# Optimization experiments

Hardware: AMD Instinct MI355X
Metric: run time of the kernel (lower is better)

## Reference

```python
"""Hybrid decoder layer with parallel head groups (Hymba-style integration).

One layer computes, on residual x (BATCH, SEQ, D_MODEL):
  x <- x + 1/2 * SwiGLU_1(RMSNorm(x))                       (macaron half-step FFN)
  h  = RMSNorm(x); z = h @ W_in                             (single combined input projection)
       z columns = [MLA group | RWKV-7 group]
  o_mla  = multi-head latent attention (low-rank q/kv, decoupled rotary key, QK-norm), causal
  o_rwkv = RWKV-7 time mixing (data-dependent decay, generalised delta-rule state), causal
  x <- x + concat(o_mla, o_rwkv) @ W_out                    (single output projection)
  x <- x + 1/2 * SwiGLU_2(RMSNorm(x))                       (macaron half-step FFN)
  x <- x + sigmoid(RMSNorm(x) @ W_gate) * (p[i] @ W_ple)    (per-layer input embedding)
Inputs: x (BATCH, SEQ, D_MODEL) f32, p (DEPTH, BATCH, SEQ, 256) f32, per-layer weights stacked
over a leading DEPTH axis. Output: (BATCH, SEQ, D_MODEL).
"""
import math
import jax, jax.numpy as jnp
from jax import lax

D_MODEL = 2048
BATCH = 2
SEQ = 4096
DEPTH = 1

PLE_DIM = 256
D_FF = 5632
EPS = 1e-6
MLA_HEADS = 8
QK_NOPE = 128
QK_ROPE = 64
QK_HEAD = QK_NOPE + QK_ROPE
V_HEAD = 128
Q_LORA = 512
KV_LORA = 256
ROPE_BASE = 10000.0
Q_BLOCK = 128
MLA_OUT = MLA_HEADS * V_HEAD
MLA_IN = Q_LORA + KV_LORA + QK_ROPE
RWKV_HEAD = 64
RWKV_HEADS = 16
RWKV_DIM = RWKV_HEADS * RWKV_HEAD
DECAY_LORA = 64
AAA_LORA = 64
GATE_LORA = 128
GN_EPS = 64e-5
RWKV_IN = 3 * RWKV_DIM + DECAY_LORA + AAA_LORA + GATE_LORA
D_MIX = MLA_OUT + RWKV_DIM
D_IN = MLA_IN + RWKV_IN


def rmsnorm(x, g, eps=EPS):
    xf = x.astype(jnp.float32)
    y = xf * lax.rsqrt(jnp.mean(xf * xf, axis=-1, keepdims=True) + eps)
    return (y * g.astype(jnp.float32)).astype(x.dtype)


def swiglu(h, w_gate, w_up, w_down):
    return (jax.nn.silu(h @ w_gate) * (h @ w_up)) @ w_down


def rope_tables(seq_len, dtype):
    inv_freq = 1.0 / (ROPE_BASE ** (jnp.arange(0, QK_ROPE, 2, dtype=jnp.float32) / QK_ROPE))
    ang = jnp.arange(seq_len, dtype=jnp.float32)[:, None] * inv_freq[None, :]
    return jnp.cos(ang)[:, None, :].astype(dtype), jnp.sin(ang)[:, None, :].astype(dtype)


def apply_rope(x, cos, sin):
    x1, x2 = jnp.split(x, 2, axis=-1)
    return jnp.concatenate([x1 * cos - x2 * sin, x2 * cos + x1 * sin], axis=-1)


def mla_group(z_mla, q_a_norm, w_q_b, kv_a_norm, w_kv_b, q_norm, k_norm):
    B, S, _ = z_mla.shape
    q_lat = z_mla[..., :Q_LORA]
    kv_lat = z_mla[..., Q_LORA:Q_LORA + KV_LORA]
    k_pe = z_mla[..., Q_LORA + KV_LORA:]
    q = (rmsnorm(q_lat, q_a_norm) @ w_q_b).reshape(B, S, MLA_HEADS, QK_HEAD)
    kv = (rmsnorm(kv_lat, kv_a_norm) @ w_kv_b).reshape(B, S, MLA_HEADS, QK_NOPE + V_HEAD)
    k_nope, v = kv[..., :QK_NOPE], kv[..., QK_NOPE:]
    k_pe = jnp.broadcast_to(k_pe[:, :, None, :], (B, S, MLA_HEADS, QK_ROPE))
    k = jnp.concatenate([k_nope, k_pe], axis=-1)
    q = rmsnorm(q, q_norm)
    k = rmsnorm(k, k_norm)
    cos, sin = rope_tables(S, q.dtype)
    q = jnp.concatenate([q[..., :QK_NOPE], apply_rope(q[..., QK_NOPE:], cos, sin)], axis=-1)
    k = jnp.concatenate([k[..., :QK_NOPE], apply_rope(k[..., QK_NOPE:], cos, sin)], axis=-1)
    q = q * (1.0 / math.sqrt(QK_HEAD))

    n_blk = S // Q_BLOCK
    qb = q.reshape(B, n_blk, Q_BLOCK, MLA_HEADS, QK_HEAD).transpose(1, 0, 2, 3, 4)
    k_pos = jnp.arange(S)

    def attend(args):
        q_i, blk = args
        s = jnp.einsum('bqhd,bkhd->bhqk', q_i, k).astype(jnp.float32)
        q_pos = blk * Q_BLOCK + jnp.arange(Q_BLOCK)
        causal = k_pos[None, :] <= q_pos[:, None]
        s = jnp.where(causal[None, None], s, -1e30)
        pr = jax.nn.softmax(s, axis=-1).astype(v.dtype)
        return jnp.einsum('bhqk,bkhd->bqhd', pr, v)

    o = lax.map(attend, (qb, jnp.arange(n_blk)))
    return o.transpose(1, 0, 2, 3, 4).reshape(B, S, MLA_OUT)


def rwkv7_group(z_rwkv, mu_shift, w0, w_w2, a0, w_a2, w_g2, k_k, k_a, r_k, ln_x_w, ln_x_b):
    B, S, _ = z_rwkv.shape
    H, N = RWKV_HEADS, RWKV_HEAD
    prev = jnp.pad(z_rwkv, ((0, 0), (1, 0), (0, 0)))[:, :-1]
    zs = z_rwkv + (prev - z_rwkv) * mu_shift
    o1, o2, o3 = RWKV_DIM, 2 * RWKV_DIM, 3 * RWKV_DIM
    o4, o5 = o3 + DECAY_LORA, o3 + DECAY_LORA + AAA_LORA
    r, k, v = zs[..., :o1], zs[..., o1:o2], zs[..., o2:o3]
    w_lo, a_lo, g_lo = zs[..., o3:o4], zs[..., o4:o5], zs[..., o5:]
    w = -jax.nn.softplus(-(w0 + jnp.tanh(w_lo) @ w_w2)) - 0.5
    decay = jnp.exp(-jnp.exp(w.astype(jnp.float32)))
    a = jax.nn.sigmoid(a0 + a_lo @ w_a2)
    g = jax.nn.sigmoid(g_lo) @ w_g2
    kk = (k * k_k).reshape(B, S, H, N).astype(jnp.float32)
    kk = kk / jnp.maximum(jnp.sqrt(jnp.sum(kk * kk, axis=-1, keepdims=True)), 1e-12)
    k = k * (1.0 + (a - 1.0) * k_a)

    def heads(t):
        return t.reshape(B, S, H, N).astype(jnp.float32)

    r_h, k_h, v_h, a_h, w_h = heads(r), heads(k), heads(v), heads(a), heads(decay)

    def step(state, inp):
        r_t, w_t, k_t, v_t, kk_t, a_t = inp
        sa = jnp.einsum('bhvk,bhk->bhv', state, -kk_t)
        state = (state * w_t[:, :, None, :]
                 + sa[..., None] * (kk_t * a_t)[:, :, None, :]
                 + v_t[..., None] * k_t[:, :, None, :])
        return state, jnp.einsum('bhvk,bhk->bhv', state, r_t)

    seq_first = lambda t: jnp.swapaxes(t, 0, 1)
    init = jnp.zeros((B, H, N, N), jnp.float32)
    _, o = lax.scan(step, init, tuple(seq_first(t) for t in (r_h, w_h, k_h, v_h, kk, a_h)))
    o = seq_first(o)
    mu = jnp.mean(o, axis=-1, keepdims=True)
    var = jnp.mean(jnp.square(o - mu), axis=-1, keepdims=True)
    o = (o - mu) * lax.rsqrt(var + GN_EPS)
    o = o * ln_x_w.reshape(H, N).astype(jnp.float32) + ln_x_b.reshape(H, N).astype(jnp.float32)
    bonus = jnp.sum(r_h * k_h * r_k.astype(jnp.float32), axis=-1, keepdims=True) * v_h
    o = (o + bonus).reshape(B, S, RWKV_DIM).astype(z_rwkv.dtype)
    return o * g


def setup_inputs(seed: int = 0) -> dict:
    key = jax.random.key(seed)
    ks = jax.random.split(key, 40)
    f32 = jnp.float32

    def dense(k, shape, fan_in, scale=1.0):
        return jax.random.normal(k, shape, f32) * (scale * fan_in ** -0.5)

    def gain(k, n):
        return 1.0 + 0.02 * jax.random.normal(k, (DEPTH, n), f32)

    L = DEPTH
    return {
        "x": jax.random.normal(ks[0], (BATCH, SEQ, D_MODEL), f32),
        "p": jax.random.normal(ks[1], (DEPTH, BATCH, SEQ, PLE_DIM), f32),
        "norm_ffn1": gain(ks[2], D_MODEL),
        "w1_gate": dense(ks[3], (L, D_MODEL, D_FF), D_MODEL),
        "w1_up": dense(ks[4], (L, D_MODEL, D_FF), D_MODEL),
        "w1_down": dense(ks[5], (L, D_FF, D_MODEL), D_FF),
        "norm_mix": gain(ks[6], D_MODEL),
        "w_in": dense(ks[7], (L, D_MODEL, D_IN), D_MODEL),
        "q_a_norm": gain(ks[8], Q_LORA),
        "w_q_b": dense(ks[9], (L, Q_LORA, MLA_HEADS * QK_HEAD), Q_LORA),
        "kv_a_norm": gain(ks[10], KV_LORA),
        "w_kv_b": dense(ks[11], (L, KV_LORA, MLA_HEADS * (QK_NOPE + V_HEAD)), KV_LORA),
        "q_norm": gain(ks[12], QK_HEAD),
        "k_norm": gain(ks[13], QK_HEAD),
        "mu_shift": jax.random.uniform(ks[14], (L, RWKV_IN), f32),
        "w0": jax.random.normal(ks[15], (L, RWKV_DIM), f32),
        "w_w2": dense(ks[16], (L, DECAY_LORA, RWKV_DIM), DECAY_LORA, 0.5),
        "a0": 0.1 * jax.random.normal(ks[17], (L, RWKV_DIM), f32),
        "w_a2": dense(ks[18], (L, AAA_LORA, RWKV_DIM), AAA_LORA),
        "w_g2": dense(ks[19], (L, GATE_LORA, RWKV_DIM), GATE_LORA),
        "k_k": 0.85 + 0.05 * jax.random.normal(ks[20], (L, RWKV_DIM), f32),
        "k_a": 1.0 + 0.05 * jax.random.normal(ks[21], (L, RWKV_DIM), f32),
        "r_k": 0.1 * jax.random.normal(ks[22], (L, RWKV_HEADS, RWKV_HEAD), f32),
        "ln_x_w": gain(ks[23], RWKV_DIM),
        "ln_x_b": 0.02 * jax.random.normal(ks[24], (L, RWKV_DIM), f32),
        "w_out": dense(ks[25], (L, D_MIX, D_MODEL), D_MIX),
        "norm_ffn2": gain(ks[26], D_MODEL),
        "w2_gate": dense(ks[27], (L, D_MODEL, D_FF), D_MODEL),
        "w2_up": dense(ks[28], (L, D_MODEL, D_FF), D_MODEL),
        "w2_down": dense(ks[29], (L, D_FF, D_MODEL), D_FF),
        "norm_ple": gain(ks[30], D_MODEL),
        "w_ple_gate": dense(ks[31], (L, D_MODEL, D_MODEL), D_MODEL),
        "w_ple_proj": dense(ks[32], (L, PLE_DIM, D_MODEL), PLE_DIM),
    }


def reference(x, p, norm_ffn1, w1_gate, w1_up, w1_down, norm_mix, w_in, q_a_norm, w_q_b,
              kv_a_norm, w_kv_b, q_norm, k_norm, mu_shift, w0, w_w2, a0, w_a2, w_g2, k_k, k_a,
              r_k, ln_x_w, ln_x_b, w_out, norm_ffn2, w2_gate, w2_up, w2_down, norm_ple,
              w_ple_gate, w_ple_proj):
    for i in range(DEPTH):
        x = x + 0.5 * swiglu(rmsnorm(x, norm_ffn1[i]), w1_gate[i], w1_up[i], w1_down[i])
        h = rmsnorm(x, norm_mix[i])
        z = h @ w_in[i]
        o_mla = mla_group(z[..., :MLA_IN], q_a_norm[i], w_q_b[i], kv_a_norm[i], w_kv_b[i],
                          q_norm[i], k_norm[i])
        o_rwkv = rwkv7_group(z[..., MLA_IN:], mu_shift[i], w0[i], w_w2[i], a0[i], w_a2[i],
                             w_g2[i], k_k[i], k_a[i], r_k[i], ln_x_w[i], ln_x_b[i])
        x = x + jnp.concatenate([o_mla, o_rwkv], axis=-1) @ w_out[i]
        x = x + 0.5 * swiglu(rmsnorm(x, norm_ffn2[i]), w2_gate[i], w2_up[i], w2_down[i])
        gate = jax.nn.sigmoid(rmsnorm(x, norm_ple[i]) @ w_ple_gate[i])
        x = x + gate * (p[i] @ w_ple_proj[i])
    return x
```

## Files before the change

### kernel.hip

```cpp
#include <hip/hip_runtime.h>
#include <cstdio>
#include <cstdint>
namespace pg8 {
#define PG8_LAS __attribute__((address_space(3)))
typedef unsigned short bf16_t;
typedef short bf16x8 __attribute__((ext_vector_type(8)));
typedef float f32x4 __attribute__((ext_vector_type(4)));
typedef unsigned u32x4 __attribute__((ext_vector_type(4)));
typedef unsigned u32x2 __attribute__((ext_vector_type(2)));
constexpr int BM = 256, BK = 64, HALF = 128, HTB = HALF * BK * 2  , STAGE_BYTES = 8 * HTB, NXCD = 8, WGM = 8;

__host__ __device__ __forceinline__ int lds_byte(int r, int c) { const int st = (r >> 4) * 2 + (c >> 5), rr = r & 15, cc = c & 31, ob = rr * 64 + cc * 2; return st * 1024 + (ob ^ (((ob >> 9) & 1) << 5)); }
__host__ __device__ __forceinline__ void stage_rc(int b, int& R, int& C) { const int st = b / 1024, sb = b % 1024, swz = sb ^ (((sb >> 9) & 1) << 5); R = (st >> 1) * 16 + swz / 64; C = (st & 1) * 32 + (swz % 64) / 2; }
__host__ __device__ __forceinline__ int perm32(int rho) { const int n = rho >> 4, i = rho & 15; return 8 * (i >> 2) + 4 * n + (i & 3); }

struct Unit { int pm, pn; };
struct Gemm { const bf16_t* A; const bf16_t* Bt; int M, N, K; int ld; size_t kofs; };

struct StaticOrder {
    int nM, nN, nwg, G, c;
    __host__ __device__ void init(int M, int N, int G_, int c_) { nM = M / BM; nN = N / BM; nwg = nM * nN; G = G_; c = c_; }
    __host__ __device__ bool next(int i, Unit& u) const {
        const long L = (long)i * G + c; if (L >= nwg) return false;
        int wgid = (int)L; { const int q = nwg / NXCD, r = nwg % NXCD, xcd = wgid % NXCD, off = wgid / NXCD; wgid = (xcd < r ? xcd * (q + 1) : r * (q + 1) + (xcd - r) * q) + off; }
        const int nig = WGM * nN, gid = wgid / nig, fm = gid * WGM, gsz = (nM - fm) < WGM ? (nM - fm) : WGM;
        u.pm = fm + ((wgid % nig) % gsz); u.pn = (wgid % nig) / gsz; return true;
    }
    __device__ __forceinline__ void a_ready(const Unit&) const {}
    __device__ __forceinline__ void done(const Unit&) const {}
};


__device__ __forceinline__ unsigned cvt_pk_bf16(float lo, float hi) { unsigned r; asm volatile("v_cvt_pk_bf16_f32 %0, %1, %2" : "=v"(r) : "v"(lo), "v"(hi)); return r; }
__device__ __forceinline__ float fast_sigmoid(float x) { return __builtin_amdgcn_rcpf(1.0f + __builtin_amdgcn_exp2f(-1.4426950408889634f * x)); }

__device__ __forceinline__ float row_rstd(const float* ss, int row) { return ss ? __builtin_amdgcn_rsqf(ss[row] * (1.0f / 2048.0f) + 1e-6f) : 1.0f; }
__device__ __forceinline__ void pf_rows_lds(PG8_LAS unsigned char* slot, const float* ss, int rowbase, int lane) {
    if (ss) { const float* src = ss + rowbase + lane;
        __builtin_amdgcn_global_load_lds((const unsigned*)src, (PG8_LAS unsigned*)slot, 4, 0, 0);
        __builtin_amdgcn_global_load_lds((const unsigned*)(src + HALF), (PG8_LAS unsigned*)(slot + 256), 4, 0, 0); }
}
__device__ __forceinline__ void rstd8_lds(float (&rs8)[2][4], const PG8_LAS unsigned char* slot, const float* ss, int fr) {
    if (ss) {
#pragma unroll
        for (int ai = 0; ai < 2; ++ai)
#pragma unroll
            for (int m = 0; m < 4; ++m) rs8[ai][m] = *(const PG8_LAS float*)(slot + ai * 256 + (m * 16 + fr) * 4);
#pragma unroll
        for (int ai = 0; ai < 2; ++ai)
#pragma unroll
            for (int m = 0; m < 4; ++m) rs8[ai][m] = __builtin_amdgcn_rsqf(rs8[ai][m] * (1.0f / 2048.0f) + 1e-6f);
    } else {
#pragma unroll
        for (int ai = 0; ai < 2; ++ai)
#pragma unroll
            for (int m = 0; m < 4; ++m) rs8[ai][m] = 1.0f;
    }
}
__device__ __forceinline__ void load_rstd8(float (&rs8)[2][4], const float* ss, int row0) {
    if (ss) {
#pragma unroll
        for (int ai = 0; ai < 2; ++ai)
#pragma unroll
            for (int m = 0; m < 4; ++m) rs8[ai][m] = ss[row0 + ai * HALF + m * 16];
#pragma unroll
        for (int ai = 0; ai < 2; ++ai)
#pragma unroll
            for (int m = 0; m < 4; ++m) rs8[ai][m] = __builtin_amdgcn_rsqf(rs8[ai][m] * (1.0f / 2048.0f) + 1e-6f);
    } else {
#pragma unroll
        for (int ai = 0; ai < 2; ++ai)
#pragma unroll
            for (int m = 0; m < 4; ++m) rs8[ai][m] = 1.0f;
    }
}
struct EpiBf16 {
    static constexpr bool PERM = true, AFTER_DRAIN = false, PF = true;
    bf16_t* O; int ldc; const float* ss;
    __device__ __forceinline__ void prefetch(PG8_LAS unsigned char* slot, const Unit& u, int wr, int lane) const { pf_rows_lds(slot, ss, u.pm * BM + wr * 64, lane); }
    __device__ __forceinline__ void operator()(const f32x4 (&acc)[2][2][4][2], const Unit& u, int wr, int wc, int fr, int fq, const PG8_LAS unsigned char* slot) const {
        const int row0 = u.pm * BM + wr * 64 + fr, col0 = u.pn * BM + wc * 32 + 8 * fq;
        float rs8[2][4];
        rstd8_lds(rs8, slot, ss, fr);
#pragma unroll
        for (int ai = 0; ai < 2; ++ai)
#pragma unroll
            for (int m = 0; m < 4; ++m) { const int row = row0 + ai * HALF + m * 16; const float rs = rs8[ai][m]; bf16_t* rowp = O + (size_t)row * ldc + col0;
#pragma unroll
                for (int bj = 0; bj < 2; ++bj) { const f32x4 v0 = acc[ai][bj][m][0] * rs, v1 = acc[ai][bj][m][1] * rs;
                    u32x4 w; w.x = cvt_pk_bf16(v0[0], v0[1]); w.y = cvt_pk_bf16(v0[2], v0[3]); w.z = cvt_pk_bf16(v1[0], v1[1]); w.w = cvt_pk_bf16(v1[2], v1[3]);
                    *(u32x4*)(rowp + bj * HALF) = w; } }
    }
};
struct EpiSwiGLU {
    static constexpr bool PERM = true, AFTER_DRAIN = false, PF = true;
    bf16_t* O; int ldc; const float* ss;
    __device__ __forceinline__ void prefetch(PG8_LAS unsigned char* slot, const Unit& u, int wr, int lane) const { pf_rows_lds(slot, ss, u.pm * BM + wr * 64, lane); }
    __device__ __forceinline__ void operator()(const f32x4 (&acc)[2][2][4][2], const Unit& u, int wr, int wc, int fr, int fq, const PG8_LAS unsigned char* slot) const {
        const int row0 = u.pm * BM + wr * 64 + fr, hid0 = u.pn * 128 + wc * 16 + 4 * fq;
        float rs8[2][4];
        rstd8_lds(rs8, slot, ss, fr);
#pragma unroll
        for (int ai = 0; ai < 2; ++ai)
#pragma unroll
            for (int m = 0; m < 4; ++m) { const int row = row0 + ai * HALF + m * 16; const float rs = rs8[ai][m]; bf16_t* rowp = O + (size_t)row * ldc + hid0;
#pragma unroll
                for (int bj = 0; bj < 2; ++bj) { const f32x4 g = acc[ai][bj][m][0] * rs, up = acc[ai][bj][m][1] * rs; float o[4];
#pragma unroll
                    for (int e = 0; e < 4; ++e) o[e] = g[e] * up[e] * fast_sigmoid(g[e]);
                    u32x2 w; w.x = cvt_pk_bf16(o[0], o[1]); w.y = cvt_pk_bf16(o[2], o[3]);
                    *(u32x2*)(rowp + bj * 64) = w; } }
    }
};
__device__ __forceinline__ f32x4 bf4_to_f32(const u32x2 w) { f32x4 r; r[0] = __builtin_bit_cast(float, w.x << 16); r[1] = __builtin_bit_cast(float, w.x & 0xffff0000u); r[2] = __builtin_bit_cast(float, w.y << 16); r[3] = __builtin_bit_cast(float, w.y & 0xffff0000u); return r; }
template <bool RB>
struct EpiRes {
    static constexpr bool PERM = false, AFTER_DRAIN = false, PF = false;
    const float* resid; int ldc; float scale; bf16_t* xb; float* ss_out;
    __device__ __forceinline__ void operator()(const f32x4 (&acc)[2][2][4][2], const Unit& u, int wr, int wc, int fr, int fq) const {
        const int row0 = u.pm * BM + wr * 64 + fr, col0 = u.pn * BM + wc * 32 + 4 * fq;
        const float* const resid_ = resid; bf16_t* const xb_ = xb; float* const ss_ = ss_out; const float scale_ = scale; const int ldc_ = ldc;
        f32x4 rs[2][2][2]; u32x2 rb[2][2][2];
#pragma unroll
        for (int bj = 0; bj < 2; ++bj)
#pragma unroll
            for (int n = 0; n < 2; ++n) { const size_t o0 = (size_t)row0 * ldc_ + col0 + bj * HALF + n * 16;
                if constexpr (RB) rb[0][bj][n] = *(const u32x2*)(xb_ + o0); else rs[0][bj][n] = *(const f32x4*)(resid_ + o0); }
#pragma unroll
        for (int gi = 0; gi < 8; ++gi) { const int ai = gi >> 2, m = gi & 3; const int row = row0 + ai * HALF + m * 16; const size_t off = (size_t)row * ldc_ + col0;
            if (gi < 7) { const size_t offn = (size_t)(row0 + ((gi + 1) >> 2) * HALF + ((gi + 1) & 3) * 16) * ldc_ + col0;
#pragma unroll
                for (int bj = 0; bj < 2; ++bj)
#pragma unroll
                    for (int n = 0; n < 2; ++n) { if constexpr (RB) rb[(gi + 1) & 1][bj][n] = *(const u32x2*)(xb_ + offn + bj * HALF + n * 16); else rs[(gi + 1) & 1][bj][n] = *(const f32x4*)(resid_ + offn + bj * HALF + n * 16); } }
            float q = 0.f;
#pragma unroll
            for (int bj = 0; bj < 2; ++bj)
#pragma unroll
                for (int n = 0; n < 2; ++n) { f32x4 r; if constexpr (RB) r = bf4_to_f32(rb[gi & 1][bj][n]); else r = rs[gi & 1][bj][n];
                    const f32x4 o = r + acc[ai][bj][m][n] * scale_;
                    u32x2 w; w.x = cvt_pk_bf16(o[0], o[1]); w.y = cvt_pk_bf16(o[2], o[3]);
                    *(u32x2*)(xb_ + off + bj * HALF + n * 16) = w;
                    q += (o[0] * o[0] + o[1] * o[1]) + (o[2] * o[2] + o[3] * o[3]); }
            q += __shfl_xor(q, 16); q += __shfl_xor(q, 32);
            if (fq == 0) __hip_atomic_fetch_add((__attribute__((address_space(1))) float*)(ss_ + row), q, __ATOMIC_RELAXED, __HIP_MEMORY_SCOPE_AGENT);
            asm volatile("" ::: "memory"); }
    }
};
struct EpiKpe {
    static constexpr bool PERM = true, AFTER_DRAIN = false, PF = false;
    float* P; int Mrows; const float* ss;
    __device__ __forceinline__ void operator()(const f32x4 (&acc)[2][2][4][2], const Unit& u, int wr, int wc, int fr, int fq) const {
        if (wc >= 2) return;
        const int row0 = u.pm * BM + wr * 64 + fr, col0 = wc * 32 + 8 * fq;
#pragma unroll
        for (int ai = 0; ai < 2; ++ai)
#pragma unroll
            for (int m = 0; m < 4; ++m) { const int row = row0 + ai * HALF + m * 16; const float rs = row_rstd(ss, row); float* dst = P + ((size_t)u.pn * Mrows + row) * 64 + col0;
                *(f32x4*)dst = acc[ai][0][m][0] * rs; *(f32x4*)(dst + 4) = acc[ai][0][m][1] * rs; }
    }
};
struct EpiF32 {
    static constexpr bool PERM = false, AFTER_DRAIN = false, PF = false;
    float* C; int ldc;
    __device__ __forceinline__ void operator()(const f32x4 (&acc)[2][2][4][2], const Unit& u, int wr, int wc, int fr, int fq) const {
        const int row0 = u.pm * BM + wr * 64 + fr, col0 = u.pn * BM + wc * 32 + 4 * fq;
#pragma unroll
        for (int ai = 0; ai < 2; ++ai)
#pragma unroll
            for (int m = 0; m < 4; ++m) { float* rowp = C + (size_t)(row0 + ai * HALF + m * 16) * ldc + col0;
#pragma unroll
                for (int bj = 0; bj < 2; ++bj)
#pragma unroll
                    for (int n = 0; n < 2; ++n) *(f32x4*)(rowp + bj * HALF + n * 16) = acc[ai][bj][m][n]; }
    }
};
struct EpiBf16NP {
    static constexpr bool PERM = false, AFTER_DRAIN = false, PF = false;
    bf16_t* C; int ldc;
    __device__ __forceinline__ void operator()(const f32x4 (&acc)[2][2][4][2], const Unit& u, int wr, int wc, int fr, int fq) const {
        const int row0 = u.pm * BM + wr * 64 + fr, col0 = u.pn * BM + wc * 32 + 4 * fq;
#pragma unroll
        for (int ai = 0; ai < 2; ++ai)
#pragma unroll
            for (int m = 0; m < 4; ++m) { bf16_t* rowp = C + (size_t)(row0 + ai * HALF + m * 16) * ldc + col0;
#pragma unroll
                for (int bj = 0; bj < 2; ++bj)
#pragma unroll
                    for (int n = 0; n < 2; ++n) { const f32x4 v = acc[ai][bj][m][n]; u32x2 w; w.x = cvt_pk_bf16(v[0], v[1]); w.y = cvt_pk_bf16(v[2], v[3]); *(u32x2*)(rowp + bj * HALF + n * 16) = w; } }
    }
};
struct EpiPle {
    static constexpr bool PERM = false, AFTER_DRAIN = false, PF = false;
    const bf16_t* x; const bf16_t* P; float* out; int ldc; const float* ss;
    __device__ __forceinline__ void operator()(const f32x4 (&acc)[2][2][4][2], const Unit& u, int wr, int wc, int fr, int fq) const {
        const int row0 = u.pm * BM + wr * 64 + fr, col0 = u.pn * BM + wc * 32 + 4 * fq;
        const bf16_t* const x_ = x; const bf16_t* const P_ = P; float* const out_ = out; const int ldc_ = ldc;
        float rs8[2][4];
        load_rstd8(rs8, ss, row0);
        u32x2 xs[2][2], ps[2][2];
#pragma unroll
        for (int n = 0; n < 2; ++n) { xs[0][n] = *(const u32x2*)(x_ + (size_t)row0 * ldc_ + col0 + n * 16); ps[0][n] = *(const u32x2*)(P_ + (size_t)row0 * ldc_ + col0 + n * 16); }
#pragma unroll
        for (int st = 0; st < 16; ++st) { const int ai = st >> 3, m = (st >> 1) & 3, bj = st & 1; const size_t off = (size_t)(row0 + ai * HALF + m * 16) * ldc_ + col0 + bj * HALF; const float rsd = rs8[ai][m];
            if (st < 15) { const int s2 = st + 1; const size_t offn = (size_t)(row0 + (s2 >> 3) * HALF + ((s2 >> 1) & 3) * 16) * ldc_ + col0 + (s2 & 1) * HALF;
#pragma unroll
                for (int n = 0; n < 2; ++n) { xs[s2 & 1][n] = *(const u32x2*)(x_ + offn + n * 16); ps[s2 & 1][n] = *(const u32x2*)(P_ + offn + n * 16); } }
#pragma unroll
            for (int n = 0; n < 2; ++n) { const f32x4 xv = bf4_to_f32(xs[st & 1][n]), pv = bf4_to_f32(ps[st & 1][n]); f32x4 o;
#pragma unroll
                for (int e = 0; e < 4; ++e) o[e] = xv[e] + fast_sigmoid(acc[ai][bj][m][n][e] * rsd) * pv[e];
                *(f32x4*)(out_ + off + n * 16) = o; }
            asm volatile("" ::: "memory"); }
    }
};

template <class Epi, class Sched, bool ALIGN_EPI = false, bool SP2 = false>
__device__ __forceinline__ void gemm_phase(PG8_LAS unsigned char* lds, const Gemm g, const Sched S, const Epi E) {
    const int tid = threadIdx.x, wid = __builtin_amdgcn_readfirstlane(tid >> 6), lane = tid & 63, wr = wid >> 2, wc = wid & 3, fr = lane & 15, fq = lane >> 4;
    const int K = g.K, nt = K / BK, LD = g.ld ? g.ld : K;
    unsigned voffA[2], voffB[2];
#pragma unroll
    for (int i = 0; i < 2; ++i) { int R, C; stage_rc(tid * 16 + i * 8192, R, C); const int Rb = Epi::PERM ? ((R & ~31) + perm32(R & 31)) : R;
        voffA[i] = (unsigned)(R * LD + C) * 2u; voffB[i] = (unsigned)(Rb * LD + C) * 2u; }
    const size_t kstep = (size_t)(BK * 2);
    const size_t hstep = (size_t)HALF * LD * 2;
    const size_t tstep = 2 * hstep;
    const unsigned ldsw = (unsigned)wid * 1024u;
    const int aoff = lds_byte(wr * 64 + fr, fq * 8), boff = lds_byte(wc * 32 + fr, fq * 8);
#define PG8_SA(b, h) (((b) * 2 + (h)) * HTB)
#define PG8_SB(b, h) ((4 + (b) * 2 + (h)) * HTB)
#define PG8_STAGE(bufoff, gbase, voff) do { _Pragma("unroll") for (int _i = 0; _i < 2; ++_i) \
        __builtin_amdgcn_global_load_lds((const unsigned*)((const char*)(gbase) + (voff)[_i]), (PG8_LAS unsigned*)(lds + (bufoff) + ldsw + _i * 8192), 16, 0, 0); } while (0)
#define PG8_LDA(dst, b, h) do { _Pragma("unroll") for (int m = 0; m < 4; ++m) _Pragma("unroll") for (int k = 0; k < 2; ++k) dst[m][k] = *(const PG8_LAS bf16x8*)(lds + PG8_SA(b, h) + aoff + m * 2048 + k * 1024); } while (0)
#define PG8_LDB(dst, b, h) do { _Pragma("unroll") for (int n = 0; n < 2; ++n) _Pragma("unroll") for (int k = 0; k < 2; ++k) dst[n][k] = *(const PG8_LAS bf16x8*)(lds + PG8_SB(b, h) + boff + n * 2048 + k * 1024); } while (0)
#define PG8_MMA(ai, bj, At, Bt) do { __builtin_amdgcn_s_setprio(1); _Pragma("unroll") for (int m = 0; m < 4; ++m) _Pragma("unroll") for (int n = 0; n < 2; ++n) _Pragma("unroll") for (int k = 0; k < 2; ++k) \
        acc[ai][bj][m][n] = __builtin_amdgcn_mfma_f32_16x16x32_bf16(Bt[n][k], At[m][k], acc[ai][bj][m][n], 0, 0, 0); __builtin_amdgcn_s_setprio(0); } while (0)
#define PG8_WAIT_V(n) asm volatile("s_waitcnt vmcnt(" #n ")" ::: "memory")
#define PG8_WAIT_L(n) asm volatile("s_waitcnt lgkmcnt(" #n ")" ::: "memory")
#define PG8_BAR __builtin_amdgcn_s_barrier()
#define PG8_SCHED __builtin_amdgcn_sched_barrier(0)
    Unit cur, nxt; int ui = 0;
    if (!S.next(0, cur)) return;
    f32x4 acc[2][2][4][2];
#pragma unroll
    for (int a = 0; a < 2; ++a)
#pragma unroll
        for (int b = 0; b < 2; ++b)
#pragma unroll
            for (int m = 0; m < 4; ++m)
#pragma unroll
                for (int n = 0; n < 2; ++n) acc[a][b][m][n] = (f32x4){0.f, 0.f, 0.f, 0.f};
    bf16x8 At[4][2], B0[2][2], B1[2][2];
    const size_t bstep = g.kofs ? g.kofs : tstep;
    const char* cA = (const char*)g.A + (size_t)cur.pm * tstep + (size_t)cur.pn * g.kofs; const char* cB = (const char*)g.Bt + (size_t)cur.pn * bstep;
    S.a_ready(cur);
    if constexpr (SP2) {
        PG8_STAGE(PG8_SB(0, 0), cB, voffB); PG8_STAGE(PG8_SB(0, 1), cB + hstep, voffB); PG8_STAGE(PG8_SA(0, 0), cA, voffA); PG8_STAGE(PG8_SA(0, 1), cA + hstep, voffA);
        if (wr == 1) PG8_BAR;
        PG8_WAIT_V(2); PG8_BAR;
        PG8_STAGE(PG8_SB(1, 0), cB + kstep, voffB); PG8_STAGE(PG8_SA(1, 0), cA + kstep, voffA); PG8_STAGE(PG8_SB(1, 1), cB + hstep + kstep, voffB);
        PG8_WAIT_V(6); PG8_BAR;
    } else {
        PG8_STAGE(PG8_SB(0, 0), cB, voffB); PG8_STAGE(PG8_SA(0, 0), cA, voffA); PG8_STAGE(PG8_SB(0, 1), cB + hstep, voffB); PG8_STAGE(PG8_SA(0, 1), cA + hstep, voffA);
        if (wr == 1) PG8_BAR;
        PG8_WAIT_V(4); PG8_BAR;
        PG8_STAGE(PG8_SB(1, 0), cB + kstep, voffB); PG8_STAGE(PG8_SA(1, 0), cA + kstep, voffA); PG8_STAGE(PG8_SB(1, 1), cB + hstep + kstep, voffB);
        PG8_WAIT_V(6); PG8_BAR;
    }
    for (;;) {
        const bool has_next = S.next(ui + 1, nxt);
        const char* nA = has_next ? (const char*)g.A + (size_t)nxt.pm * tstep + (size_t)nxt.pn * g.kofs : cA; const char* nB = has_next ? (const char*)g.Bt + (size_t)nxt.pn * bstep : cB;
        for (int t = 0; t < nt; t += 2) {
            const bool last = (t == nt - 2);
            const char* a1 = cA + (size_t)(t + 1) * kstep;
            const char* a2 = last ? nA : cA + (size_t)(t + 2) * kstep; const char* b2 = last ? nB : cB + (size_t)(t + 2) * kstep;
            const char* a3 = a2 + kstep; const char* b3 = b2 + kstep;
            if (last && has_next) S.a_ready(nxt);
            if constexpr (Epi::PF) { if (last) E.prefetch(lds + STAGE_BYTES + wid * 512, cur, wr, lane); }
            if constexpr (SP2) {
            PG8_LDB(B0, 0, 0); PG8_LDB(B1, 0, 1); PG8_SCHED; PG8_LDA(At, 0, 0); PG8_STAGE(PG8_SA(1, 1), a1 + hstep, voffA);
            PG8_WAIT_V(8); PG8_WAIT_L(0); PG8_BAR; PG8_MMA(0, 0, At, B0); PG8_MMA(0, 1, At, B1); PG8_BAR; PG8_SCHED;
            PG8_LDA(At, 0, 1); PG8_STAGE(PG8_SB(0, 0), b2, voffB); PG8_STAGE(PG8_SB(0, 1), b2 + hstep, voffB); PG8_STAGE(PG8_SA(0, 0), a2, voffA);
            PG8_WAIT_V(8); PG8_WAIT_L(0); PG8_BAR; PG8_MMA(1, 0, At, B0); PG8_MMA(1, 1, At, B1); PG8_BAR; PG8_SCHED;
            PG8_LDB(B0, 1, 0); PG8_LDB(B1, 1, 1); PG8_SCHED; PG8_LDA(At, 1, 0); PG8_STAGE(PG8_SA(0, 1), a2 + hstep, voffA);
            PG8_WAIT_V(8); PG8_WAIT_L(0); PG8_BAR; PG8_MMA(0, 0, At, B0); PG8_MMA(0, 1, At, B1); PG8_BAR; PG8_SCHED;
            PG8_LDA(At, 1, 1); PG8_STAGE(PG8_SB(1, 0), b3, voffB); PG8_STAGE(PG8_SB(1, 1), b3 + hstep, voffB); PG8_STAGE(PG8_SA(1, 0), a3, voffA);
            PG8_WAIT_V(8); PG8_WAIT_L(0); PG8_BAR; PG8_MMA(1, 0, At, B0); PG8_MMA(1, 1, At, B1); PG8_BAR; PG8_SCHED;
            } else {
            PG8_LDB(B0, 0, 0); PG8_SCHED; PG8_LDA(At, 0, 0); PG8_STAGE(PG8_SA(1, 1), a1 + hstep, voffA);
            PG8_WAIT_L(8); PG8_BAR; PG8_WAIT_L(0); PG8_MMA(0, 0, At, B0); PG8_BAR; PG8_SCHED;
            PG8_LDB(B1, 0, 1); PG8_STAGE(PG8_SB(0, 0), b2, voffB);
            PG8_BAR; PG8_WAIT_L(0); PG8_MMA(0, 1, At, B1); PG8_BAR;
            PG8_LDA(At, 0, 1); PG8_STAGE(PG8_SA(0, 0), a2, voffA);
            PG8_BAR; PG8_WAIT_L(0); PG8_MMA(1, 0, At, B0); PG8_BAR; PG8_SCHED;
            PG8_STAGE(PG8_SB(0, 1), b2 + hstep, voffB);
            PG8_WAIT_V(6); PG8_BAR; PG8_MMA(1, 1, At, B1); PG8_BAR;
            PG8_LDB(B0, 1, 0); PG8_SCHED; PG8_LDA(At, 1, 0); PG8_STAGE(PG8_SA(0, 1), a2 + hstep, voffA);
            PG8_WAIT_L(8); PG8_BAR; PG8_WAIT_L(0); PG8_MMA(0, 0, At, B0); PG8_BAR; PG8_SCHED;
            PG8_LDB(B1, 1, 1); PG8_STAGE(PG8_SB(1, 0), b3, voffB);
            PG8_BAR; PG8_WAIT_L(0); PG8_MMA(0, 1, At, B1); PG8_BAR;
            PG8_LDA(At, 1, 1); PG8_STAGE(PG8_SA(1, 0), a3, voffA);
            PG8_BAR; PG8_WAIT_L(0); PG8_MMA(1, 0, At, B0); PG8_BAR; PG8_SCHED;
            PG8_STAGE(PG8_SB(1, 1), b3 + hstep, voffB);
            PG8_WAIT_V(6); PG8_BAR; PG8_MMA(1, 1, At, B1); PG8_BAR;
            }
        }
        if constexpr (ALIGN_EPI) { if (wr == 0) PG8_BAR; }
        if constexpr (!Epi::AFTER_DRAIN) { if constexpr (Epi::PF) E(acc, cur, wr, wc, fr, fq, lds + STAGE_BYTES + wid * 512); else E(acc, cur, wr, wc, fr, fq); S.done(cur); }
        if (!has_next) break;
#pragma unroll
        for (int a = 0; a < 2; ++a)
#pragma unroll
            for (int b = 0; b < 2; ++b)
#pragma unroll
                for (int m = 0; m < 4; ++m)
#pragma unroll
                    for (int n = 0; n < 2; ++n) acc[a][b][m][n] = (f32x4){0.f, 0.f, 0.f, 0.f};
        cur = nxt; cA = nA; cB = nB; ++ui;
        if constexpr (ALIGN_EPI) { if (wr == 1) PG8_BAR; }
    }
    PG8_WAIT_V(0);
    if constexpr (!ALIGN_EPI) { if (wr == 0) PG8_BAR; }
    PG8_BAR;
    if constexpr (Epi::AFTER_DRAIN) { E.fused(acc, cur, wr, wc, fr, fq, lds, wid, lane); S.done(cur); }
#undef PG8_SA
#undef PG8_SB
#undef PG8_STAGE
#undef PG8_LDA
#undef PG8_LDB
#undef PG8_MMA
#undef PG8_WAIT_V
#undef PG8_WAIT_L
#undef PG8_BAR
#undef PG8_SCHED
}
}

#ifndef MK_N_LAUNCHES
#define MK_N_LAUNCHES 1
#endif
#ifndef PROBE_PHASE
#define PROBE_PHASE -1
#endif
#define REP(k) (((k) == PROBE_PHASE) ? 2 : 1)
constexpr int NPH = 16;
constexpr int N_LAUNCHES = MK_N_LAUNCHES;
constexpr int NWAVES = 8, NTHR = 512;
constexpr int BATCH = 2, SEQ = 4096, T = BATCH * SEQ, DM = 2048, FF = 5632, PLE = 256;
constexpr int MLA_H = 8, QKH = 192, VH = 128, QL = 512, KVL = 256;
constexpr int RH = 16, RD = 1024;
constexpr int ZW = 4096;
constexpr int Z_R = 768, Z_K = 1792, Z_V = 2816, Z_LORA = 3840;
constexpr int LW = 3072;
constexpr float EPS = 1e-6f, GN_EPS = 64e-5f;
constexpr float QSCALE = 1.4426950408889634f * 0.07216878364870322f;

constexpr size_t MiB = 1u << 20;
constexpr size_t WS_CTL = 0, CTL_ZERO_BYTES = 1 * MiB;
constexpr size_t WS_ROPE = 1 * MiB;
constexpr size_t WS_BONUS = 2 * MiB;
constexpr size_t WS_WIN = 3 * MiB;
constexpr size_t WS_WQB = 20 * MiB;
constexpr size_t WS_WKVB = WS_WQB + 1536 * 512 * 2;
constexpr size_t WS_WLORA = WS_WKVB + 2048 * 256 * 2;
constexpr size_t WS_WOUT = 25 * MiB;
constexpr size_t WS_WPG = 33 * MiB;
constexpr size_t WS_WPP = 41 * MiB;
constexpr size_t WS_WGU = 42 * MiB;
constexpr size_t WS_WD = 86 * MiB;
constexpr size_t WS_WD2 = 3 * MiB;
static_assert(WS_WD2 + (size_t)2048 * 5632 * 2 <= WS_WOUT && WS_WPP + 2048 * 256 * 2 <= WS_WGU, "ws map 2");
constexpr size_t WS_H = 108 * MiB;
constexpr size_t WS_U = 140 * MiB;
constexpr size_t WS_X = 228 * MiB;
constexpr size_t WS_END = 408 * MiB;
constexpr size_t WS_Z = WS_U, WS_AQ = WS_U + 64 * MiB, WS_AKV = WS_AQ + 8 * MiB, WS_AL = WS_AKV + 4 * MiB, WS_KPEP = WS_AL + 4 * MiB;
constexpr size_t WS_WKPE = WS_WIN + 16 * MiB;
constexpr size_t WS_QRAW = WS_X, WS_KVRAW = WS_X + 24 * MiB, WS_LORA = WS_X + 56 * MiB;
constexpr size_t WS_QH = WS_X + 104 * MiB, WS_KH = WS_X + 128 * MiB, WS_VT = WS_X + 152 * MiB;
constexpr size_t WS_OMIX = WS_X;
constexpr size_t WS_TRT = WS_WGU;
constexpr size_t WS_SLOT = WS_TRT + 32 * MiB;
constexpr size_t WS_RRT = WS_SLOT + 32 * MiB;
constexpr size_t WS_G2T = WS_RRT + 16 * MiB;
constexpr size_t WS_VCG = WS_AQ;
static_assert(WS_G2T + 8 * MiB <= WS_U && WS_VCG + 16 * MiB <= WS_X, "chunk matrices");
constexpr size_t WS_OTMP = WS_X + 32 * MiB;
constexpr size_t WS_AST = WS_X + 172 * MiB;
constexpr size_t WS_PB = WS_X + 168 * MiB, WS_PPLE = WS_X + 8 * MiB;
static_assert(WS_WLORA + 3072 * 256 * 2 <= WS_WOUT && WS_VT + 16 * MiB <= WS_END && WS_AL + 4 * MiB <= WS_X, "ws map");
constexpr int CW_BAR = 4096, CW_QUEUE = 64, CW_SS = 32768;

constexpr int RING_OFF = 0, RING_BYTES = 131072;
constexpr int LDSCTL_OFF = 157696, MISC_OFF = LDSCTL_OFF + 320;
constexpr int LDS_BYTES = 159744;

#define GAS __attribute__((address_space(1)))
#define LAS __attribute__((address_space(3)))
typedef unsigned short bf16;
typedef unsigned v4u __attribute__((ext_vector_type(4)));
typedef unsigned v2u __attribute__((ext_vector_type(2)));
typedef float f32x4 __attribute__((ext_vector_type(4)));
typedef float f32x2 __attribute__((ext_vector_type(2)));
typedef float f32x16 __attribute__((ext_vector_type(16)));
typedef short bf16x8 __attribute__((ext_vector_type(8)));
typedef GAS unsigned gu32;
#define RLX_AGENT __ATOMIC_RELAXED, __HIP_MEMORY_SCOPE_AGENT
#define LDS_WAIT() asm volatile("s_waitcnt lgkmcnt(0)" ::: "memory")
#define VM_WAIT() asm volatile("s_waitcnt vmcnt(0)" ::: "memory")
__device__ __forceinline__ unsigned f2bf(float f) { unsigned u = __builtin_bit_cast(unsigned, f); return (u + 0x7fffu + ((u >> 16) & 1u)) >> 16; }
__device__ __forceinline__ unsigned pk2(float lo, float hi) { return f2bf(lo) | (f2bf(hi) << 16); }
__device__ __forceinline__ float bf2f(unsigned short h) { return __builtin_bit_cast(float, (unsigned)h << 16); }
__device__ __forceinline__ float bflo(unsigned w) { return __builtin_bit_cast(float, w << 16); }
__device__ __forceinline__ float bfhi(unsigned w) { return __builtin_bit_cast(float, w & 0xffff0000u); }
__device__ __forceinline__ float sigmoidf_(float x) { return __builtin_amdgcn_rcpf(1.0f + __builtin_amdgcn_exp2f(-1.4426950408889634f * x)); }
__device__ __forceinline__ float wave_sum(float v) {
#pragma unroll
    for (int o = 1; o < 64; o <<= 1) v += __shfl_xor(v, o);
    return v;
}

#define XB_TMO      128
#define XB_XCNT(j)  (256  + 64 * (j))
#define XB_XSUB(j)  (1280 + 64 * (j))
#define XB_XGEN(j)  (2304 + 64 * (j))
#define XB_TOP      3328
#define XB_TOPGEN   3392
#define XCD_BAR_WORDS 3456
#define XB_SPIN_CAP (1u << 18)

__device__ __forceinline__ unsigned xb_ld(unsigned* p)              { return __hip_atomic_load(p, __ATOMIC_RELAXED, __HIP_MEMORY_SCOPE_AGENT); }
__device__ __forceinline__ unsigned xb_add(unsigned* p, unsigned v) { return __hip_atomic_fetch_add(p, v, __ATOMIC_RELAXED, __HIP_MEMORY_SCOPE_AGENT); }
__device__ __forceinline__ unsigned xb_xcc_id() { return (unsigned)__builtin_amdgcn_s_getreg((3 << 11) | 20) & 0xFu; }
#define XB_SPIN(cond, bar) do { unsigned _sp = 0; while (cond) { __builtin_amdgcn_s_sleep(1); \
    if ((++_sp & 255u) == 0u) { if (xb_ld(&(bar)[XB_TMO])) break; if (_sp > XB_SPIN_CAP) { atomicAdd(&(bar)[XB_TMO], 1u); break; } } } } while (0)

struct XcdBarrier {
    unsigned* bar; unsigned x;
    volatile LAS unsigned* st;
};

__device__ __forceinline__ XcdBarrier xcd_barrier_post(unsigned* bar, volatile LAS unsigned* st) {
    XcdBarrier b; b.bar = bar; b.x = xb_xcc_id(); b.st = st;
    if (threadIdx.x == 0) (void)xb_add(&bar[XB_XCNT(b.x)], 1u);
    return b;
}
__device__ __forceinline__ void xcd_barrier_complete(unsigned* bar, unsigned x, unsigned& nloc, unsigned& nx) {
    const unsigned G = gridDim.x * gridDim.y * gridDim.z;
    unsigned sum, cnt, mine, sp = 0u;
    for (;;) {
        sum = 0u; cnt = 0u; mine = 0u;
#pragma unroll
        for (unsigned j = 0; j < 16; ++j) { const unsigned c = xb_ld(&bar[XB_XCNT(j)]); sum += c; cnt += (c > 0u) ? 1u : 0u; mine = (j == x) ? c : mine; }
        if (sum == G) break;
        __builtin_amdgcn_s_sleep(1);
        if ((++sp & 255u) == 0u) { if (xb_ld(&bar[XB_TMO])) break; if (sp > XB_SPIN_CAP) { atomicAdd(&bar[XB_TMO], 1u); break; } }
    }
    nloc = mine > 0u ? mine : 1u; nx = cnt > 0u ? cnt : 1u;
}

__device__ __forceinline__ void xcd_barrier(const XcdBarrier& b) {
    asm volatile("s_waitcnt vmcnt(0)" ::: "memory");
    __syncthreads();
    if (threadIdx.x == 0) {
        unsigned* bar = b.bar;
        __builtin_amdgcn_s_waitcnt(0);
        unsigned nloc = b.st[0], nx = b.st[1];
        if (nloc == 0u) { xcd_barrier_complete(bar, b.x, nloc, nx); b.st[0] = nloc; b.st[1] = nx; }
        const unsigned old = xb_add(&bar[XB_XSUB(b.x)], 1u);
        const unsigned gen = old / nloc;
        if (old + 1u == (gen + 1u) * nloc) {
            __builtin_amdgcn_fence(__ATOMIC_RELEASE, "agent");
            asm volatile("s_waitcnt vmcnt(0)" ::: "memory");
            const unsigned og = xb_add(&bar[XB_TOP], 1u);
            const unsigned tg = og / nx;
            if (og + 1u == (tg + 1u) * nx) xb_add(&bar[XB_TOPGEN], 1u);
            else XB_SPIN(xb_ld(&bar[XB_TOPGEN]) == tg, bar);
            __builtin_amdgcn_fence(__ATOMIC_ACQUIRE, "agent");
            xb_add(&bar[XB_XGEN(b.x)], 1u);
            asm volatile("s_waitcnt vmcnt(0)" ::: "memory");
        } else {
            XB_SPIN(xb_ld(&bar[XB_XGEN(b.x)]) == gen, bar);
            __builtin_amdgcn_fence(__ATOMIC_ACQUIRE, "agent");
            asm volatile("s_waitcnt vmcnt(0)" ::: "memory");
        }
    }
    __syncthreads();
}


struct Args { const float* in[33]; float* out; unsigned char* ws; int ph_lo, ph_hi; };

struct WJob { const float* W0; const float* W1; const float* gain; bf16* dst; int K, N, NP, KD, koff, mode, LDN, coff, skip_at, skip_by, nlo; };
__device__ __forceinline__ int job_items(const WJob& j) { return (j.KD / 64) * (j.NP / 32); }
__device__ __forceinline__ bf16* tr_load(const WJob& j, int item, int lane, f32x4 (&v)[8]) {
    const int nblk = j.NP / 32, kb = item / nblk, nb = item % nblk, k0 = 64 * kb, n0 = j.nlo + 32 * nb;
    const int g = lane & 7, kc = lane >> 3, np = n0 + 4 * g, kk = k0 + 8 * kc;
    const float* W = j.W0; int col = np + j.coff + (np >= j.skip_at ? j.skip_by : 0); bool nvalid = np < j.N;
    if (j.mode == 1) { const int i = np & 7, jj = np >> 3; const ptrdiff_t dW = j.W1 - j.W0; W = j.W0 + ((i < 4) ? (ptrdiff_t)0 : dW); col = 4 * jj; nvalid = true; }
#pragma unroll
    for (int i = 0; i < 8; ++i) {
        const int k = kk + i - j.koff;
        const bool ok = nvalid && k >= 0 && k < j.K;
        v[i] = (f32x4){0.f, 0.f, 0.f, 0.f};
        if (ok) { v[i] = __builtin_nontemporal_load((const GAS f32x4*)(W + (size_t)k * j.LDN + col)); if (j.gain) v[i] = v[i] * j.gain[k]; }
    }
    return j.dst + (size_t)np * j.KD + kk;
}
__device__ __forceinline__ void tr_store(const WJob& j, const f32x4 (&v)[8], bf16* d) {
#pragma unroll
    for (int q = 0; q < 4; ++q) { v4u o; o.x = pk2(v[0][q], v[1][q]); o.y = pk2(v[2][q], v[3][q]); o.z = pk2(v[4][q], v[5][q]); o.w = pk2(v[6][q], v[7][q]);
        *(GAS v4u*)(d + (size_t)q * j.KD) = o; }
}
__device__ __forceinline__ WJob mk_job(const float* W0, const float* W1, const float* gain, bf16* dst, int K, int N, int NP, int KD, int koff, int mode, int LDN = 0, int coff = 0, int skip_at = 1 << 30, int skip_by = 0, int nlo = 0) {
    WJob j; j.W0 = W0; j.W1 = W1; j.gain = gain; j.dst = dst; j.K = K; j.N = N; j.NP = NP; j.KD = KD; j.koff = koff; j.mode = mode; j.LDN = LDN ? LDN : N; j.coff = coff; j.skip_at = skip_at; j.skip_by = skip_by; j.nlo = nlo; return j;
}
__device__ __forceinline__ void run_job(const WJob& j, int gw, int NGW, int& base, LAS float* scr, int lane) {
    const int n = job_items(j);
    int first = (gw - base) % NGW; if (first < 0) first += NGW;
    (void)scr;
    for (int it = first; it < n; it += 2 * NGW) {
        f32x4 va[8], vb[8]; bf16* db = nullptr; const bool hb = it + NGW < n;
        bf16* da = tr_load(j, it, lane, va);
        if (hb) db = tr_load(j, it + NGW, lane, vb);
        tr_store(j, va, da);
        if (hb) tr_store(j, vb, db);
    }
    base = (base + n) % NGW;
}

__device__ __forceinline__ void rms_row_bf16(const float* xrow, bf16* orow, int lane) {
    const GAS f32x4* xr = (const GAS f32x4*)xrow + lane;
    f32x4 v[8]; float s = 0.f;
#pragma unroll
    for (int j = 0; j < 8; ++j) { v[j] = xr[64 * j]; s += (v[j].x * v[j].x + v[j].y * v[j].y) + (v[j].z * v[j].z + v[j].w * v[j].w); }
    const float rstd = 1.0f / sqrtf(wave_sum(s) * (1.f / DM) + EPS);
    GAS unsigned long long* o8 = (GAS unsigned long long*)orow + lane;
#pragma unroll
    for (int j = 0; j < 8; ++j) o8[64 * j] = (unsigned long long)pk2(v[j].x * rstd, v[j].y * rstd) | ((unsigned long long)pk2(v[j].z * rstd, v[j].w * rstd) << 32);
}
__device__ __forceinline__ void rms_pass(const float* X, bf16* H, int gw, int NGW, int lane) {
    for (int m = gw; m < T; m += NGW) rms_row_bf16(X + (size_t)m * DM, H + (size_t)m * DM, lane);
}
__device__ __forceinline__ void xb_pass(const float* X, bf16* XB, float* ss, int gw, int NGW, int lane) {
    for (int m = gw; m < T; m += 2 * NGW) {
        const int m2 = m + NGW; const bool hb = m2 < T;
        const GAS f32x4* xa = (const GAS f32x4*)(X + (size_t)m * DM) + lane; const GAS f32x4* xb = (const GAS f32x4*)(X + (size_t)(hb ? m2 : m) * DM) + lane;
        f32x4 va[8], vb[8]; float sa = 0.f, sb = 0.f;
#pragma unroll
        for (int j = 0; j < 8; ++j) va[j] = __builtin_nontemporal_load(xa + 64 * j);
#pragma unroll
        for (int j = 0; j < 8; ++j) vb[j] = __builtin_nontemporal_load(xb + 64 * j);
#pragma unroll
        for (int j = 0; j < 8; ++j) { sa += (va[j].x * va[j].x + va[j].y * va[j].y) + (va[j].z * va[j].z + va[j].w * va[j].w); sb += (vb[j].x * vb[j].x + vb[j].y * vb[j].y) + (vb[j].z * vb[j].z + vb[j].w * vb[j].w); }
        sa = wave_sum(sa); sb = wave_sum(sb);
        GAS unsigned long long* oa = (GAS unsigned long long*)(XB + (size_t)m * DM) + lane;
#pragma unroll
        for (int j = 0; j < 8; ++j) oa[64 * j] = (unsigned long long)pk2(va[j].x, va[j].y) | ((unsigned long long)pk2(va[j].z, va[j].w) << 32);
        if (lane == 0) ss[m] = sa;
        if (hb) { GAS unsigned long long* ob = (GAS unsigned long long*)(XB + (size_t)m2 * DM) + lane;
#pragma unroll
            for (int j = 0; j < 8; ++j) ob[64 * j] = (unsigned long long)pk2(vb[j].x, vb[j].y) | ((unsigned long long)pk2(vb[j].z, vb[j].w) << 32);
            if (lane == 0) ss[m2] = sb; }
    }
}

__device__ __forceinline__ void prep_a_row(int t, const bf16* Z, const float* mu, bf16* AQ, bf16* AKV, bf16* AL, int lane) {
    const bf16* zr = Z + (size_t)t * ZW;
    {
        const v4u w = *(const GAS v4u*)(zr + lane * 8);
        float x[8] = {bflo(w.x), bfhi(w.x), bflo(w.y), bfhi(w.y), bflo(w.z), bfhi(w.z), bflo(w.w), bfhi(w.w)};
        float s = 0.f;
#pragma unroll
        for (int e = 0; e < 8; ++e) s += x[e] * x[e];
        const float rstd = 1.0f / sqrtf(wave_sum(s) * (1.f / QL) + EPS);
        v4u o; o.x = pk2(x[0] * rstd, x[1] * rstd); o.y = pk2(x[2] * rstd, x[3] * rstd); o.z = pk2(x[4] * rstd, x[5] * rstd); o.w = pk2(x[6] * rstd, x[7] * rstd);
        *(GAS v4u*)(AQ + (size_t)t * QL + lane * 8) = o;
    }
    {
        const v2u w = *(const GAS v2u*)(zr + QL + lane * 4);
        float x[4] = {bflo(w.x), bfhi(w.x), bflo(w.y), bfhi(w.y)};
        const float s = (x[0] * x[0] + x[1] * x[1]) + (x[2] * x[2] + x[3] * x[3]);
        const float rstd = 1.0f / sqrtf(wave_sum(s) * (1.f / KVL) + EPS);
        v2u o; o.x = pk2(x[0] * rstd, x[1] * rstd); o.y = pk2(x[2] * rstd, x[3] * rstd);
        *(GAS v2u*)(AKV + (size_t)t * KVL + lane * 4) = o;
    }
    {
        const v2u w = *(const GAS v2u*)(zr + Z_LORA + lane * 4);
        v2u wp; wp.x = 0u; wp.y = 0u;
        if ((t % SEQ) != 0) wp = *(const GAS v2u*)(zr - ZW + Z_LORA + lane * 4);
        const f32x4 m4 = *(const GAS f32x4*)(mu + (Z_LORA - Z_R) + lane * 4);
        float c[4] = {bflo(w.x), bfhi(w.x), bflo(w.y), bfhi(w.y)}, p[4] = {bflo(wp.x), bfhi(wp.x), bflo(wp.y), bfhi(wp.y)}, o[4];
#pragma unroll
        for (int e = 0; e < 4; ++e) { const float zs = c[e] + (p[e] - c[e]) * m4[e];
            float r;
            if (lane < 16) r = 1.0f - 2.0f * __builtin_amdgcn_rcpf(__builtin_amdgcn_exp2f(2.8853900817779268f * zs) + 1.0f);
            else if (lane < 32) r = zs;
            else r = sigmoidf_(zs);
            o[e] = r; }
        v2u ow; ow.x = pk2(o[0], o[1]); ow.y = pk2(o[2], o[3]);
        *(GAS v2u*)(AL + (size_t)t * 256 + lane * 4) = ow;
    }
}

template <int CTRL> __device__ __forceinline__ float dpp_add(float x) { return x + __builtin_bit_cast(float, __builtin_amdgcn_update_dpp(0, __builtin_bit_cast(int, x), CTRL, 0xF, 0xF, true)); }
__device__ __forceinline__ float allreduce16(float x) { x = dpp_add<0xB1>(x); x = dpp_add<0x4E>(x); x = dpp_add<0x141>(x); x = dpp_add<0x140>(x); return x; }
__device__ __forceinline__ float wave_sum_dpp(float x) { x = allreduce16(x); x += __shfl_xor(x, 16); x += __shfl_xor(x, 32); return x; }
__device__ __forceinline__ float allreduce64(float x) { x = allreduce16(x); float a_ = x, b_ = x;
    asm volatile("s_nop 1\n\tv_permlane16_swap_b32 %0, %1" : "+v"(a_), "+v"(b_));
    x = a_ + b_; a_ = x; b_ = x;
    asm volatile("s_nop 1\n\tv_permlane32_swap_b32 %0, %1" : "+v"(a_), "+v"(b_));
    return a_ + b_; }
__device__ __forceinline__ void kpe_task(int task, const bf16* XB, const bf16* WK, const float* ss, float* KPE, LAS unsigned char* lds, int tid) {
    const int lane = tid & 63, wv = __builtin_amdgcn_readfirstlane(tid >> 6), r32 = lane & 31, hi = lane >> 5, r0 = task * 32;
    f32x16 acc0, acc1;
#pragma unroll
    for (int r = 0; r < 16; ++r) { acc0[r] = 0.f; acc1[r] = 0.f; }
    const bf16* ap = XB + (size_t)(r0 + r32) * DM + 256 * wv + 8 * hi;
    const bf16* bp0 = WK + (size_t)r32 * DM + 256 * wv + 8 * hi; const bf16* bp1 = bp0 + (size_t)32 * DM;
#pragma unroll
    for (int half = 0; half < 2; ++half) {
        bf16x8 a[8], b0[8], b1[8];
#pragma unroll
        for (int ks = 0; ks < 8; ++ks) { const int ko = (half * 8 + ks) * 16; a[ks] = *(const GAS bf16x8*)(ap + ko); b0[ks] = *(const GAS bf16x8*)(bp0 + ko); b1[ks] = *(const GAS bf16x8*)(bp1 + ko); }
#pragma unroll
        for (int ks = 0; ks < 8; ++ks) { acc0 = __builtin_amdgcn_mfma_f32_32x32x16_bf16(a[ks], b0[ks], acc0, 0, 0, 0); acc1 = __builtin_amdgcn_mfma_f32_32x32x16_bf16(a[ks], b1[ks], acc1, 0, 0, 0); }
    }
    LAS float* red = (LAS float*)lds;
#pragma unroll
    for (int r = 0; r < 16; ++r) { red[(wv * 32 + r) * 64 + lane] = acc0[r]; red[(wv * 32 + 16 + r) * 64 + lane] = acc1[r]; }
    __syncthreads();
#pragma unroll
    for (int q = 0; q < 4; ++q) { const int reg = 4 * wv + q; float s = 0.f;
#pragma unroll
        for (int w = 0; w < 8; ++w) s += red[(w * 32 + reg) * 64 + lane];
        const int tile = reg >> 4, rr = reg & 15, row = r0 + (rr & 3) + 8 * (rr >> 2) + 4 * hi, col = 32 * tile + r32;
        KPE[(size_t)row * 64 + col] = s * __builtin_amdgcn_rsqf(ss[row] * (1.0f / 2048.0f) + 1e-6f); }
    __syncthreads();
}
__device__ __forceinline__ int vpos(int kl) { const int ko = kl & 15; return (kl & 48) + 8 * ((ko >> 2) & 1) + 4 * (ko >> 3) + (ko & 3); }
__device__ __forceinline__ void mla_prep_task(int task, const bf16* QRAW, const bf16* KVRAW, const float* qn, const float* kn, const f32x2* rope,
                                              bf16* Qh, bf16* Kh, bf16* Vt, int lane, const float* KPEP) {
    const int ws = task & 7, tile = (task >> 3) & 63, bh = task >> 9, b = bh >> 3, h = bh & 7;
    const float qg0 = qn[lane], qg1 = qn[64 + lane], qg2 = qn[128 + lane], kg0 = kn[lane], kg1 = kn[64 + lane], kg2 = kn[128 + lane];
    unsigned short qx[8][3], kx[8][2], vx[8][2]; float kpe[8];
#pragma unroll
    for (int i = 0; i < 8; ++i) { const int t = b * SEQ + tile * 64 + ws * 8 + i;
        const bf16* qr = QRAW + (size_t)t * 1536 + h * QKH; const bf16* kr = KVRAW + (size_t)t * 2048 + h * 256;
        qx[i][0] = qr[lane]; qx[i][1] = qr[64 + lane]; qx[i][2] = qr[128 + lane];
        kx[i][0] = kr[lane]; kx[i][1] = kr[64 + lane];
        kpe[i] = KPEP[(size_t)t * 64 + lane];
        vx[i][0] = kr[128 + lane]; vx[i][1] = kr[192 + lane]; }
#pragma unroll
    for (int i = 0; i < 8; ++i) {
        const int kl = ws * 8 + i, s = tile * 64 + kl;
        const f32x2 cs = rope[s * 32 + (lane & 31)];
        const float sgn = (lane < 32) ? -1.0f : 1.0f;
        {   float x0 = bf2f(qx[i][0]), x1 = bf2f(qx[i][1]), x2 = bf2f(qx[i][2]);
            const float rstd = __builtin_amdgcn_rsqf(wave_sum_dpp(x0 * x0 + x1 * x1 + x2 * x2) * (1.f / QKH) + EPS);
            x0 *= rstd * qg0; x1 *= rstd * qg1; x2 *= rstd * qg2;
            const float pr = __shfl_xor(x2, 32);
            x2 = x2 * cs.x + sgn * pr * cs.y;
            bf16* qo = Qh + ((size_t)bh * SEQ + s) * QKH;
            qo[lane] = (bf16)f2bf(x0 * QSCALE); qo[64 + lane] = (bf16)f2bf(x1 * QSCALE); qo[128 + lane] = (bf16)f2bf(x2 * QSCALE); }
        {   float x0 = bf2f(kx[i][0]), x1 = bf2f(kx[i][1]), x2 = kpe[i];
            const float rstd = __builtin_amdgcn_rsqf(wave_sum_dpp(x0 * x0 + x1 * x1 + x2 * x2) * (1.f / QKH) + EPS);
            x0 *= rstd * kg0; x1 *= rstd * kg1; x2 *= rstd * kg2;
            const float pr = __shfl_xor(x2, 32);
            x2 = x2 * cs.x + sgn * pr * cs.y;
            bf16* ko = Kh + ((size_t)bh * SEQ + s) * QKH;
            ko[lane] = (bf16)f2bf(x0); ko[64 + lane] = (bf16)f2bf(x1); ko[128 + lane] = (bf16)f2bf(x2); }
    }
    {   bf16* vt = Vt + ((size_t)bh * 64 + tile) * 8192 + 16 * (ws >> 1) + 4 * (ws & 1);
        v2u a0, a1, c0, c1;
        a0.x = (unsigned)vx[0][0] | ((unsigned)vx[1][0] << 16); a0.y = (unsigned)vx[2][0] | ((unsigned)vx[3][0] << 16);
        a1.x = (unsigned)vx[4][0] | ((unsigned)vx[5][0] << 16); a1.y = (unsigned)vx[6][0] | ((unsigned)vx[7][0] << 16);
        c0.x = (unsigned)vx[0][1] | ((unsigned)vx[1][1] << 16); c0.y = (unsigned)vx[2][1] | ((unsigned)vx[3][1] << 16);
        c1.x = (unsigned)vx[4][1] | ((unsigned)vx[5][1] << 16); c1.y = (unsigned)vx[6][1] | ((unsigned)vx[7][1] << 16);
        *(GAS v2u*)(vt + lane * 64) = a0; *(GAS v2u*)(vt + lane * 64 + 8) = a1;
        *(GAS v2u*)(vt + (64 + lane) * 64) = c0; *(GAS v2u*)(vt + (64 + lane) * 64 + 8) = c1; }
}

namespace att {
constexpr int KROW = 400, VROW = 144, KT = 64 * KROW, VTB = 128 * VROW, BUFB = KT + VTB, WSF_OFF = 2 * BUFB;
static_assert(WSF_OFF + 8 * 32 * 4 <= RING_BYTES, "attention LDS");
static_assert(RING_OFF + pg8::STAGE_BYTES + 8 * 512 <= LDSCTL_OFF, "GEMM epilogue prefetch slots");
__device__ __forceinline__ int crow(int r, int hi) { return (r & 3) + 8 * (r >> 2) + 4 * hi; }
__device__ __forceinline__ bf16x8 pack8(const f32x16& p, int b0) {
    v4u w; w.x = pg8::cvt_pk_bf16(p[b0], p[b0 + 1]); w.y = pg8::cvt_pk_bf16(p[b0 + 2], p[b0 + 3]); w.z = pg8::cvt_pk_bf16(p[b0 + 4], p[b0 + 5]); w.w = pg8::cvt_pk_bf16(p[b0 + 6], p[b0 + 7]);
    return __builtin_bit_cast(bf16x8, w);
}
__device__ __forceinline__ void attn_unit(int bh, int qb, int part, const bf16* Qh, const bf16* Kh, const bf16* Vt, bf16* Odst, int opitch, f32x2* ST, LAS unsigned char* lds) {
    const int tid = threadIdx.x, lane = tid & 63, wid = __builtin_amdgcn_readfirstlane(tid >> 6), r32 = lane & 31, hi = lane >> 5;
    const int b = bh >> 3, h = bh & 7, NTP = 2 * (qb + 1);
    const char* Kg = (const char*)(Kh + (size_t)bh * SEQ * QKH);
    const char* Vg = (const char*)(Vt + (size_t)bh * 64 * 8192);
    const int q0 = qb * 256 + wid * 32;
    bf16x8 qf[12];
    {   const bf16* qp = Qh + ((size_t)bh * SEQ + q0 + r32) * QKH + hi * 8;
#pragma unroll
        for (int ks = 0; ks < 12; ++ks) qf[ks] = *(const GAS bf16x8*)(qp + ks * 16); }
    v4u kst[3], vst[2];
    int kdst[3], vdst[2];
#pragma unroll
    for (int i = 0; i < 3; ++i) { const int c = tid + 512 * i; kdst[i] = (c / 24) * KROW + (c % 24) * 16; }
#pragma unroll
    for (int i = 0; i < 2; ++i) { const int c = tid + 512 * i; vdst[i] = KT + (c >> 3) * VROW + (c & 7) * 16; }
#define ATT_LOAD(j) do { const char* kg = Kg + (size_t)(j) * (64 * QKH * 2); const char* vg = Vg + (size_t)(j) * 16384; \
        _Pragma("unroll") for (int i_ = 0; i_ < 3; ++i_) kst[i_] = *(const GAS v4u*)(kg + (tid + 512 * i_) * 16); \
        _Pragma("unroll") for (int i_ = 0; i_ < 2; ++i_) vst[i_] = *(const GAS v4u*)(vg + (tid + 512 * i_) * 16); } while (0)
#define ATT_STORE(buf) do { LAS unsigned char* bs = lds + (buf) * BUFB; \
        _Pragma("unroll") for (int i_ = 0; i_ < 3; ++i_) *(LAS v4u*)(bs + kdst[i_]) = kst[i_]; \
        _Pragma("unroll") for (int i_ = 0; i_ < 2; ++i_) *(LAS v4u*)(bs + vdst[i_]) = vst[i_]; } while (0)
    ATT_LOAD(part); ATT_STORE(0);
#pragma unroll
    for (int ks = 0; ks < 12; ++ks) asm volatile("" : "+v"(qf[ks]));
    __syncthreads();
    float m = -1e30f, l = 0.f;
    f32x16 o[4];
#pragma unroll
    for (int d = 0; d < 4; ++d)
#pragma unroll
        for (int r = 0; r < 16; ++r) o[d][r] = 0.f;
    LAS float* wsf = (LAS float*)(lds + WSF_OFF) + wid * 32;
    for (int it = 0; it < NTP; ++it) {
        const int j = 2 * it + part;
        if (it + 1 < NTP) ATT_LOAD(j + 2);
        const int k0 = j * 64;
        if (k0 <= q0) {
            const LAS unsigned char* kb = lds + (it & 1) * BUFB; const LAS unsigned char* vb = kb + KT;
            f32x16 p0, p1;
#pragma unroll
            for (int r = 0; r < 16; ++r) { p0[r] = 0.f; p1[r] = 0.f; }
            __builtin_amdgcn_s_setprio(1);
#pragma unroll
            for (int ks = 0; ks < 12; ++ks) {
                const bf16x8 a0 = *(const LAS bf16x8*)(kb + r32 * KROW + ks * 32 + hi * 16);
                const bf16x8 a1 = *(const LAS bf16x8*)(kb + (32 + r32) * KROW + ks * 32 + hi * 16);
                p0 = __builtin_amdgcn_mfma_f32_32x32x16_bf16(a0, qf[ks], p0, 0, 0, 0);
                p1 = __builtin_amdgcn_mfma_f32_32x32x16_bf16(a1, qf[ks], p1, 0, 0, 0);
            }
            __builtin_amdgcn_s_setprio(0);
            if (k0 + 63 > q0) {
                const int q = q0 + r32;
#pragma unroll
                for (int r = 0; r < 16; ++r) { const int key = k0 + crow(r, hi); if (key > q) p0[r] = -1e30f; if (key + 32 > q) p1[r] = -1e30f; }
            }
            float mx = fmaxf(p0[0], p1[0]);
#pragma unroll
            for (int r = 1; r < 16; ++r) mx = fmaxf(mx, fmaxf(p0[r], p1[r]));
            mx = fmaxf(mx, __shfl_xor(mx, 32));
            const float mn = fmaxf(m, mx);
            if (__any(mn > m)) {
                const float al = __builtin_amdgcn_exp2f(m - mn); l *= al; m = mn;
                if (hi == 0) wsf[r32] = al;
                LDS_WAIT();
#pragma unroll
                for (int g = 0; g < 4; ++g) { const f32x4 a4 = *(const LAS f32x4*)(wsf + 8 * g + 4 * hi);
#pragma unroll
                    for (int d = 0; d < 4; ++d)
#pragma unroll
                        for (int e = 0; e < 4; ++e) o[d][4 * g + e] *= a4[e]; }
            }
            float ps = 0.f;
#pragma unroll
            for (int r = 0; r < 16; ++r) { p0[r] = __builtin_amdgcn_exp2f(p0[r] - m); p1[r] = __builtin_amdgcn_exp2f(p1[r] - m); ps += p0[r] + p1[r]; }
            l += ps;
            bf16x8 pa[4]; pa[0] = pack8(p0, 0); pa[1] = pack8(p0, 8); pa[2] = pack8(p1, 0); pa[3] = pack8(p1, 8);
            __builtin_amdgcn_s_setprio(1);
#pragma unroll
            for (int d = 0; d < 4; ++d)
#pragma unroll
                for (int ks = 0; ks < 4; ++ks) {
                    const bf16x8 bv = *(const LAS bf16x8*)(vb + (32 * d + r32) * VROW + ks * 32 + hi * 16);
                    o[d] = __builtin_amdgcn_mfma_f32_32x32x16_bf16(pa[ks], bv, o[d], 0, 0, 0);
                }
            __builtin_amdgcn_s_setprio(0);
        }
        if (it + 1 < NTP) ATT_STORE((it + 1) & 1);
        __syncthreads();
    }
#undef ATT_LOAD
#undef ATT_STORE
    l += __shfl_xor(l, 32);
    const float inv = (l > 0.f) ? 1.0f / l : 0.f;
    if (hi == 0) { wsf[r32] = inv; ST[((size_t)(b * SEQ) + q0 + r32) * MLA_H + h] = (f32x2){m, l}; }
    LDS_WAIT();
    bf16* ob = Odst + ((size_t)(b * SEQ) + q0) * opitch + h * VH + r32;
#pragma unroll
    for (int g = 0; g < 4; ++g) { const f32x4 a4 = *(const LAS f32x4*)(wsf + 8 * g + 4 * hi);
#pragma unroll
        for (int e = 0; e < 4; ++e) { const int row = crow(4 * g + e, hi);
#pragma unroll
            for (int d = 0; d < 4; ++d) ob[(size_t)row * opitch + 32 * d] = (bf16)f2bf(o[d][4 * g + e] * a4[e]); } }
    LDS_WAIT();
}
__device__ __forceinline__ void attn_merge_item(int item, bf16* Omix, const bf16* OTMP, const f32x2* ST, int lane) {
    const int t = item >> 1, h = (item & 1) * 4 + (lane >> 4), dd = (lane & 15) * 8;
    const f32x2 s0 = ST[(size_t)t * MLA_H + h], s1 = ST[(size_t)(T + t) * MLA_H + h];
    const float M = fmaxf(s0.x, s1.x);
    float w0 = s0.y * __builtin_amdgcn_exp2f(s0.x - M), w1 = s1.y * __builtin_amdgcn_exp2f(s1.x - M);
    const float inv = __builtin_amdgcn_rcpf(w0 + w1); w0 *= inv; w1 *= inv;
    bf16* op = Omix + (size_t)t * 2048 + h * VH + dd;
    const v4u a = *(const GAS v4u*)op, bq = *(const GAS v4u*)(OTMP + (size_t)t * 1024 + h * VH + dd);
    v4u o; o.x = pk2(w0 * bflo(a.x) + w1 * bflo(bq.x), w0 * bfhi(a.x) + w1 * bfhi(bq.x)); o.y = pk2(w0 * bflo(a.y) + w1 * bflo(bq.y), w0 * bfhi(a.y) + w1 * bfhi(bq.y));
    o.z = pk2(w0 * bflo(a.z) + w1 * bflo(bq.z), w0 * bfhi(a.z) + w1 * bfhi(bq.z)); o.w = pk2(w0 * bflo(a.w) + w1 * bflo(bq.w), w0 * bfhi(a.w) + w1 * bfhi(bq.w));
    *(GAS v4u*)op = o;
}
}

namespace ck {
constexpr int CH = 32, NCH = SEQ / CH;
constexpr int PCK = 72, PKC = 32, PCC = 32;
constexpr int O_AT = 0, O_BT = 4608, O_KT = 9216, O_RT = 13824;
constexpr int O_P0 = 0, O_PT0 = 2048, O_P1 = 4096, O_PT1 = 6144, O_TT0 = 8192, O_TT1 = 10240, O_MAK = 12288, O_MBRT = 14336, O_G1 = 16384;
constexpr int O_AT2 = 0, O_VKT = 4096;
constexpr int O_ATT = 18432, O_RTT = 22528, O_BBT = 26624, O_KBT = 30720, O_VC = 34816, O_GC = 38912;
constexpr int UNIT_LDS = 39424, UNITS_PER_WG = 4;
static_assert(O_GC + 256 <= UNIT_LDS && UNITS_PER_WG * UNIT_LDS <= LDSCTL_OFF, "chunk_pre LDS");
typedef float ck_f32x2 __attribute__((ext_vector_type(2))); typedef __bf16 ck_bf16x2 __attribute__((ext_vector_type(2)));
__device__ __forceinline__ unsigned cvt2(float lo, float hi) { ck_f32x2 v = {lo, hi}; ck_bf16x2 b = __builtin_convertvector(v, ck_bf16x2); return __builtin_bit_cast(unsigned, b); }
__device__ __forceinline__ int crow(int r, int hi) { return (r & 3) + 8 * (r >> 2) + 4 * hi; }
__device__ __forceinline__ void zero16(f32x16& a) {
#pragma unroll
    for (int r = 0; r < 16; ++r) a[r] = 0.f; }
template <int KD> __device__ __forceinline__ void mm(f32x16& acc, const LAS unsigned char* X, int px, int xr0, const LAS unsigned char* YT, int py, int yr0, int r32, int hi) {
#pragma unroll
    for (int ks = 0; ks < KD / 16; ++ks) {
        const bf16x8 a = *(const LAS bf16x8*)(X + ((xr0 + r32) * px + ks * 16 + 8 * hi) * 2);
        const bf16x8 b = *(const LAS bf16x8*)(YT + ((yr0 + r32) * py + ks * 16 + 8 * hi) * 2);
        acc = __builtin_amdgcn_mfma_f32_32x32x16_bf16(a, b, acc, 0, 0, 0);
    }
}
__device__ __forceinline__ void storeT(const f32x16& acc, LAS unsigned char* dst, int pd, int r0, int c0, int r32, int hi) {
#pragma unroll
    for (int g = 0; g < 4; ++g) { v2u w; w.x = cvt2(acc[4 * g], acc[4 * g + 1]); w.y = cvt2(acc[4 * g + 2], acc[4 * g + 3]);
        *(LAS v2u*)(dst + ((r0 + r32) * pd + c0 + 8 * g + 4 * hi) * 2) = w; }
}
__device__ __forceinline__ void storeTg(const f32x16& acc, bf16* dst, int pd, int r0, int c0, int r32, int hi) {
#pragma unroll
    for (int g = 0; g < 4; ++g) { v2u w; w.x = cvt2(acc[4 * g], acc[4 * g + 1]); w.y = cvt2(acc[4 * g + 2], acc[4 * g + 3]);
        *(GAS v2u*)(dst + (size_t)(r0 + r32) * pd + c0 + 8 * g + 4 * hi) = w; }
}
__device__ __forceinline__ bf16x8 idfrag(int ks, int r32, int hi) {
    bf16x8 f;
#pragma unroll
    for (int j = 0; j < 8; ++j) f[j] = (ks * 16 + 8 * hi + j == r32) ? (short)0x3F80 : (short)0;
    return f;
}

struct Bat { unsigned short zr[8], zk[8], zv[8], lw[8], la[8]; };
#define CKA_LOAD(B, zp_, lp_, tb) do { _Pragma("unroll") for (int i = 0; i < 8; ++i) { const bf16* z1 = (zp_) + (size_t)((tb) + i) * ZW; B.zr[i] = z1[Z_R]; B.zk[i] = z1[Z_K]; B.zv[i] = z1[Z_V]; \
            B.lw[i] = (lp_)[(size_t)((tb) + i) * LW]; B.la[i] = (lp_)[(size_t)((tb) + i) * LW + 1024]; } } while (0)
__device__ __forceinline__ void preload(int unit, const bf16* Z, const bf16* L, Bat& B0, Bat& B1, unsigned short& qr, unsigned short& qk, unsigned short& qv, int lane) {
    const int chain = unit >> 7, c = unit & 127, b = chain >> 4, h = chain & 15, ch = h * 64 + lane, t0 = b * SEQ + c * CH;
    const bf16* zp = Z + (size_t)t0 * ZW + ch; const bf16* lp = L + (size_t)t0 * LW + ch;
    qr = 0; qk = 0; qv = 0;
    if (c > 0) { qr = zp[Z_R - ZW]; qk = zp[Z_K - ZW]; qv = zp[Z_V - ZW]; }
    CKA_LOAD(B0, zp, lp, 0); CKA_LOAD(B1, zp, lp, 8);
}
__device__ __forceinline__ void chunk_pre(int unit, const bf16* Z, const bf16* L, const float* mu, const float* w0, const float* a0, const float* k_k, const float* k_a, const float* r_k,
                                          float* BONUS, bf16* TRT, unsigned* SLOT, bf16* RRT, bf16* G2T, bf16* VCG, LAS unsigned char* lds, int lane,
                                          Bat& B0, Bat& B1, unsigned short& qr, unsigned short& qk, unsigned short& qv, int nxt) {
    const int chain = unit >> 7, c = unit & 127, b = chain >> 4, h = chain & 15, ch = h * 64 + lane, r32 = lane & 31, hi = lane >> 5;
    const int t0 = b * SEQ + c * CH;
    LAS bf16* At = (LAS bf16*)(lds + O_AT); LAS bf16* Bt = (LAS bf16*)(lds + O_BT); LAS bf16* Kt = (LAS bf16*)(lds + O_KT); LAS bf16* Rt = (LAS bf16*)(lds + O_RT);
    LAS bf16* AtT = (LAS bf16*)(lds + O_ATT); LAS bf16* RtT = (LAS bf16*)(lds + O_RTT); LAS bf16* BbT = (LAS bf16*)(lds + O_BBT); LAS bf16* KbT = (LAS bf16*)(lds + O_KBT);
    LAS bf16* Vc = (LAS bf16*)(lds + O_VC);
    {
        const float mu_r = mu[ch], mu_k = mu[1024 + ch], mu_v = mu[2048 + ch], w0c = w0[ch], a0c = a0[ch], kkc = k_k[ch], kac = k_a[ch], rkc = r_k[ch];
        const bf16* zp = Z + (size_t)t0 * ZW + ch; const bf16* lp = L + (size_t)t0 * LW + ch;
        float pr = bf2f(qr), pk = bf2f(qk), pv = bf2f(qv);
        float gam = 1.0f, mybon = 0.f;
        unsigned aRow = (unsigned)(size_t)(At + lane), aCol = (unsigned)(size_t)(AtT + lane * PKC);
        asm volatile("" : "+v"(aRow), "+v"(aCol));
#define CK_W16(base, off, v) (*(LAS bf16*)(size_t)((base) + (unsigned)(off)) = (v))
#define CKA_PROC(B, tb) do { unsigned short at8[8], rt8[8], vv8[8]; \
        _Pragma("unroll") for (int hf = 0; hf < 2; ++hf) { float r4[4], dec4[4], a4[4], kk4[4], kp4[4], n24[4], bo4[4]; \
        _Pragma("unroll") for (int j = 0; j < 4; ++j) { const int i = 4 * hf + j; \
            const float rc = bf2f(B.zr[i]), kc = bf2f(B.zk[i]), vc = bf2f(B.zv[i]); \
            r4[j] = rc + (pr - rc) * mu_r; const float k_ = kc + (pk - kc) * mu_k; vv8[i] = (unsigned short)(cvt2(vc + (pv - vc) * mu_v, 0.f) & 0xffffu); \
            pr = rc; pk = kc; pv = vc; \
            dec4[j] = __builtin_amdgcn_exp2f(-0.8750612633917001f * sigmoidf_(w0c + bf2f(B.lw[i]))); \
            a4[j] = sigmoidf_(a0c + bf2f(B.la[i])); \
            kk4[j] = k_ * kkc; n24[j] = kk4[j] * kk4[j]; \
            kp4[j] = k_ * (1.0f + (a4[j] - 1.0f) * kac); bo4[j] = r4[j] * kp4[j] * rkc; } \
        _Pragma("unroll") for (int j = 0; j < 4; ++j) { n24[j] = wave_sum_dpp(n24[j]); bo4[j] = wave_sum_dpp(bo4[j]); }     \
        _Pragma("unroll") for (int j = 0; j < 4; ++j) { const int i = 4 * hf + j, t = (tb) + i; \
            const float kk = kk4[j] * __builtin_amdgcn_rsqf(fmaxf(n24[j], 1e-24f)); \
            mybon = (lane == t) ? bo4[j] : mybon; \
            const float gprev = gam; gam *= dec4[j]; const float ig = __builtin_amdgcn_rcpf(gam); \
            const unsigned ar = cvt2(-gprev * kk, gam * r4[j]), bk = cvt2(kk * a4[j] * ig, kp4[j] * ig); \
            at8[i] = (unsigned short)(ar & 0xffffu); rt8[i] = (unsigned short)(ar >> 16); \
            CK_W16(aRow, t * PCK * 2, at8[i]); \
            CK_W16(aRow, (O_BT - O_AT) + t * PCK * 2, (bf16)(bk & 0xffffu)); CK_W16(aRow, (O_KT - O_AT) + t * PCK * 2, (bf16)(bk >> 16)); \
            CK_W16(aRow, (O_RT - O_AT) + t * PCK * 2, rt8[i]); } } \
          \
        { v4u q_; q_.x = at8[0] | ((unsigned)at8[1] << 16); q_.y = at8[2] | ((unsigned)at8[3] << 16); q_.z = at8[4] | ((unsigned)at8[5] << 16); q_.w = at8[6] | ((unsigned)at8[7] << 16); \
          *(LAS v4u*)(size_t)(aCol + (unsigned)((tb) * 2)) = q_; \
          q_.x = rt8[0] | ((unsigned)rt8[1] << 16); q_.y = rt8[2] | ((unsigned)rt8[3] << 16); q_.z = rt8[4] | ((unsigned)rt8[5] << 16); q_.w = rt8[6] | ((unsigned)rt8[7] << 16); \
          *(LAS v4u*)(size_t)(aCol + (unsigned)((O_RTT - O_ATT) + (tb) * 2)) = q_; \
          q_.x = vv8[0] | ((unsigned)vv8[1] << 16); q_.y = vv8[2] | ((unsigned)vv8[3] << 16); q_.z = vv8[4] | ((unsigned)vv8[5] << 16); q_.w = vv8[6] | ((unsigned)vv8[7] << 16); \
          *(LAS v4u*)(size_t)(aCol + (unsigned)((O_VC - O_ATT) + (tb) * 2)) = q_; } } while (0)
        CKA_PROC(B0, 0); asm volatile("" ::: "memory"); CKA_LOAD(B0, zp, lp, 16); asm volatile("" ::: "memory");
        CKA_PROC(B1, 8); asm volatile("" ::: "memory"); CKA_LOAD(B1, zp, lp, 24); asm volatile("" ::: "memory");
        CKA_PROC(B0, 16); asm volatile("" ::: "memory"); CKA_PROC(B1, 24); asm volatile("" ::: "memory");
#undef CKA_PROC
#undef CK_W16
        if (lane < CH) BONUS[(size_t)(t0 + lane) * RH + h] = mybon;
        const float gcr = bf2f((bf16)(cvt2(gam, 0.f) & 0xffffu));
        ((LAS float*)(lds + O_GC))[lane] = gcr;
#pragma unroll
        for (int t = 0; t < CH; t += 8) { v4u qb, qk;
            qb.x = cvt2(bf2f(Bt[t * PCK + lane]) * gam, bf2f(Bt[(t + 1) * PCK + lane]) * gam); qb.y = cvt2(bf2f(Bt[(t + 2) * PCK + lane]) * gam, bf2f(Bt[(t + 3) * PCK + lane]) * gam);
            qb.z = cvt2(bf2f(Bt[(t + 4) * PCK + lane]) * gam, bf2f(Bt[(t + 5) * PCK + lane]) * gam); qb.w = cvt2(bf2f(Bt[(t + 6) * PCK + lane]) * gam, bf2f(Bt[(t + 7) * PCK + lane]) * gam);
            qk.x = cvt2(bf2f(Kt[t * PCK + lane]) * gam, bf2f(Kt[(t + 1) * PCK + lane]) * gam); qk.y = cvt2(bf2f(Kt[(t + 2) * PCK + lane]) * gam, bf2f(Kt[(t + 3) * PCK + lane]) * gam);
            qk.z = cvt2(bf2f(Kt[(t + 4) * PCK + lane]) * gam, bf2f(Kt[(t + 5) * PCK + lane]) * gam); qk.w = cvt2(bf2f(Kt[(t + 6) * PCK + lane]) * gam, bf2f(Kt[(t + 7) * PCK + lane]) * gam);
            *(LAS v4u*)(BbT + lane * PKC + t) = qb; *(LAS v4u*)(KbT + lane * PKC + t) = qk; }
    }
    f32x16 accM, accMT, accG2, accT, accMakT, accMbr;
    zero16(accM); zero16(accMT); zero16(accMakT); zero16(accMbr); zero16(accG2);
    mm<64>(accM, lds + O_BT, PCK, 0, lds + O_AT, PCK, 0, r32, hi);
    mm<64>(accMT, lds + O_AT, PCK, 0, lds + O_BT, PCK, 0, r32, hi);
    mm<64>(accMakT, lds + O_AT, PCK, 0, lds + O_KT, PCK, 0, r32, hi);
    mm<64>(accMbr, lds + O_BT, PCK, 0, lds + O_RT, PCK, 0, r32, hi);
    mm<64>(accG2, lds + O_KT, PCK, 0, lds + O_RT, PCK, 0, r32, hi);
#pragma unroll
    for (int r = 0; r < 16; ++r) { const int row = crow(r, hi);
        accM[r] = (row < r32) ? accM[r] : 0.f; accMT[r] = (r32 < row) ? accMT[r] : 0.f; accMakT[r] = (r32 < row) ? accMakT[r] : 0.f;
        accMbr[r] = (row <= r32) ? accMbr[r] : 0.f; accG2[r] = (row <= r32) ? accG2[r] : 0.f; }
    asm volatile("" : "+v"(accM), "+v"(accMT), "+v"(accMakT), "+v"(accMbr), "+v"(accG2));
    storeT(accMT, lds + O_P0, PCC, 0, 0, r32, hi);
    storeT(accM, lds + O_PT0, PCC, 0, 0, r32, hi);
    storeT(accMakT, lds + O_MAK, PCC, 0, 0, r32, hi);
    storeT(accMbr, lds + O_MBRT, PCC, 0, 0, r32, hi);
    accT = accM;
#pragma unroll
    for (int r = 0; r < 16; ++r) if (crow(r, hi) == r32) accT[r] += 1.0f;
    storeT(accT, lds + O_TT0, PCC, 0, 0, r32, hi);
    if (nxt >= 0) preload(nxt, Z, L, B0, B1, qr, qk, qv, lane);
    {   f32x16 aP, aPT;
        zero16(aP); zero16(aPT);
        mm<32>(aP, lds + O_P0, PCC, 0, lds + O_PT0, PCC, 0, r32, hi); mm<32>(aPT, lds + O_PT0, PCC, 0, lds + O_P0, PCC, 0, r32, hi);
        storeT(aPT, lds + O_P1, PCC, 0, 0, r32, hi); storeT(aP, lds + O_PT1, PCC, 0, 0, r32, hi);
        mm<32>(accT, lds + O_P1, PCC, 0, lds + O_TT0, PCC, 0, r32, hi); storeT(accT, lds + O_TT1, PCC, 0, 0, r32, hi);
        zero16(aP); zero16(aPT);
        mm<32>(aP, lds + O_P1, PCC, 0, lds + O_PT1, PCC, 0, r32, hi); mm<32>(aPT, lds + O_PT1, PCC, 0, lds + O_P1, PCC, 0, r32, hi);
        storeT(aPT, lds + O_P0, PCC, 0, 0, r32, hi); storeT(aP, lds + O_PT0, PCC, 0, 0, r32, hi);
        mm<32>(accT, lds + O_P0, PCC, 0, lds + O_TT1, PCC, 0, r32, hi); storeT(accT, lds + O_TT0, PCC, 0, 0, r32, hi);
        zero16(aP); zero16(aPT);
        mm<32>(aP, lds + O_P0, PCC, 0, lds + O_PT0, PCC, 0, r32, hi); mm<32>(aPT, lds + O_PT0, PCC, 0, lds + O_P0, PCC, 0, r32, hi);
        storeT(aPT, lds + O_P1, PCC, 0, 0, r32, hi); storeT(aP, lds + O_PT1, PCC, 0, 0, r32, hi);
        mm<32>(accT, lds + O_P1, PCC, 0, lds + O_TT0, PCC, 0, r32, hi); storeT(accT, lds + O_TT1, PCC, 0, 0, r32, hi);
        zero16(aPT);
        mm<32>(aPT, lds + O_PT1, PCC, 0, lds + O_P1, PCC, 0, r32, hi);
        storeT(aPT, lds + O_P0, PCC, 0, 0, r32, hi);
        mm<32>(accT, lds + O_P0, PCC, 0, lds + O_TT1, PCC, 0, r32, hi); storeT(accT, lds + O_TT0, PCC, 0, 0, r32, hi);
    }
    {   f32x16 acc; zero16(acc);
        mm<32>(acc, lds + O_TT0, PCC, 0, lds + O_MAK, PCC, 0, r32, hi);
        storeT(acc, lds + O_G1, PCC, 0, 0, r32, hi);
#pragma unroll
        for (int kb = 0; kb < 2; ++kb) { zero16(acc);
            mm<32>(acc, lds + O_TT0, PCC, 0, lds + O_ATT, PKC, 32 * kb, r32, hi);
            storeT(acc, lds + O_AT2, PKC, 32 * kb, 0, r32, hi); }
        mm<32>(accG2, lds + O_G1, PCC, 0, lds + O_MBRT, PCC, 0, r32, hi);
        storeTg(accG2, G2T + (size_t)unit * 1024, 32, 0, 0, r32, hi);
        const bf16x8 id0 = idfrag(0, r32, hi), id1 = idfrag(1, r32, hi);
#pragma unroll
        for (int kb = 0; kb < 2; ++kb) { zero16(acc);
            mm<32>(acc, lds + O_AT2, PKC, 32 * kb, lds + O_MBRT, PCC, 0, r32, hi);
            acc = __builtin_amdgcn_mfma_f32_32x32x16_bf16(*(const LAS bf16x8*)(lds + O_RTT + ((32 * kb + r32) * PKC + 8 * hi) * 2), id0, acc, 0, 0, 0);
            acc = __builtin_amdgcn_mfma_f32_32x32x16_bf16(*(const LAS bf16x8*)(lds + O_RTT + ((32 * kb + r32) * PKC + 16 + 8 * hi) * 2), id1, acc, 0, 0, 0);
            storeTg(acc, RRT + (size_t)unit * 2048, 64, 0, 32 * kb, r32, hi); }
        const float gcv0 = ((const LAS float*)(lds + O_GC))[r32], gcv1 = ((const LAS float*)(lds + O_GC))[32 + r32];
#pragma unroll
        for (int rb = 0; rb < 2; ++rb)
#pragma unroll
            for (int cb = 0; cb < 2; ++cb) { zero16(acc);
                mm<32>(acc, lds + O_AT2, PKC, 32 * rb, lds + O_BBT, PKC, 32 * cb, r32, hi);
                if (rb == cb) { const float gv = cb ? gcv1 : gcv0;
#pragma unroll
                    for (int r = 0; r < 16; ++r) if (crow(r, hi) == r32) acc[r] += gv; }
                storeTg(acc, TRT + (size_t)unit * 4096, 64, 32 * cb, 32 * rb, r32, hi); }
#pragma unroll
        for (int cb = 0; cb < 2; ++cb) { zero16(acc);
            mm<32>(acc, lds + O_G1, PCC, 0, lds + O_BBT, PKC, 32 * cb, r32, hi);
            acc = __builtin_amdgcn_mfma_f32_32x32x16_bf16(id0, *(const LAS bf16x8*)(lds + O_KBT + ((32 * cb + r32) * PKC + 8 * hi) * 2), acc, 0, 0, 0);
            acc = __builtin_amdgcn_mfma_f32_32x32x16_bf16(id1, *(const LAS bf16x8*)(lds + O_KBT + ((32 * cb + r32) * PKC + 16 + 8 * hi) * 2), acc, 0, 0, 0);
            storeT(acc, lds + O_VKT, PKC, 32 * cb, 0, r32, hi); }
#pragma unroll
        for (int vb = 0; vb < 2; ++vb)
#pragma unroll
            for (int kb = 0; kb < 2; ++kb) { zero16(acc);
                mm<32>(acc, lds + O_VKT, PKC, 32 * kb, lds + O_VC, PKC, 32 * vb, r32, hi);
                v4u q0, q1; q0.x = cvt2(acc[0], acc[1]); q0.y = cvt2(acc[2], acc[3]); q0.z = cvt2(acc[4], acc[5]); q0.w = cvt2(acc[6], acc[7]);
                q1.x = cvt2(acc[8], acc[9]); q1.y = cvt2(acc[10], acc[11]); q1.z = cvt2(acc[12], acc[13]); q1.w = cvt2(acc[14], acc[15]);
                GAS v4u* sl = (GAS v4u*)(SLOT + (size_t)unit * 2048 + ((vb * 2 + kb) * 64 + lane) * 8);
                sl[0] = q0; sl[1] = q1; }
        {   const LAS v4u* vs = (const LAS v4u*)(lds + O_VC + lane * PKC * 2);
            GAS v4u* vd = (GAS v4u*)(VCG + (size_t)unit * 2048 + lane * 32);
            vd[0] = vs[0]; vd[1] = vs[1]; vd[2] = vs[2]; vd[3] = vs[3]; }
    }
}

constexpr int CHN_SLOT = 17408, CHN_S = 2 * CHN_SLOT, CHN_PT = 72;
#define CHN_BAR() do { asm volatile("s_waitcnt lgkmcnt(0)" ::: "memory"); __builtin_amdgcn_s_barrier(); asm volatile("" ::: "memory"); } while (0)
__device__ __forceinline__ void rwkv_chain(int chain, const bf16* TRT, unsigned* SLOT, LAS unsigned char* lds, int tid) {
    const int lane = tid & 63, wv = __builtin_amdgcn_readfirstlane(tid >> 6), r32 = lane & 31, hi = lane >> 5;
    constexpr int NIT = NCH - 1;
    if (wv >= 2 && wv < 6) {
        const int lt = tid - 128;
        const unsigned char* gT = (const unsigned char*)(TRT + (size_t)chain * NCH * 4096);
        const unsigned char* gS = (const unsigned char*)(SLOT + (size_t)chain * NCH * 2048);
        const bool isT = lt < 128;
        const unsigned char* gsrc = isT ? gT + lt * 64 : gS + (lt - 128) * 64;
        const int ldst = isT ? ((lt >> 1) * (CHN_PT * 2) + (lt & 1) * 64) : (64 * CHN_PT * 2 + (lt - 128) * 64);
        struct Set { v4u q[4]; };
        Set R0, R1, R2, R3, R4, R5, R6, R7;
#define CH_RAW(R, c_) do { const int cc_ = ((c_) < NIT) ? (c_) : NIT - 1; const unsigned char* p_ = gsrc + (size_t)cc_ * 8192; \
        _Pragma("unroll") for (int i_ = 0; i_ < 4; ++i_) R.q[i_] = *(const GAS v4u*)(p_ + 16 * i_); } while (0)
#define CH_PUT(R, buf) do { LAS unsigned char* d_ = lds + (buf) * CHN_SLOT + ldst; \
        _Pragma("unroll") for (int i_ = 0; i_ < 4; ++i_) *(LAS v4u*)(d_ + 16 * i_) = R.q[i_]; } while (0)
#define CH_ITER(R, c_) do { CH_PUT(R, ((c_) + 1) & 1); CH_RAW(R, (c_) + 9); CHN_BAR(); } while (0)
        CH_RAW(R0, 0); CH_RAW(R1, 1); CH_RAW(R2, 2); CH_RAW(R3, 3); CH_RAW(R4, 4); CH_RAW(R5, 5); CH_RAW(R6, 6); CH_RAW(R7, 7);
        CH_PUT(R0, 0); CH_RAW(R0, 8);
        CHN_BAR();
        for (int c = 0; c + 7 < NIT; c += 8) { CH_ITER(R1, c); CH_ITER(R2, c + 1); CH_ITER(R3, c + 2); CH_ITER(R4, c + 3); CH_ITER(R5, c + 4); CH_ITER(R6, c + 5); CH_ITER(R7, c + 6); CH_ITER(R0, c + 7); }
        CH_ITER(R1, 120); CH_ITER(R2, 121); CH_ITER(R3, 122); CH_ITER(R4, 123); CH_ITER(R5, 124); CH_ITER(R6, 125); CH_ITER(R7, 126);
#undef CH_RAW
#undef CH_PUT
#undef CH_ITER
    } else if (wv < 2) {
        const int vb = wv;
        LAS unsigned char* sl = lds + CHN_S + vb * (32 * CHN_PT * 2);
        for (int i = lane; i < 32 * CHN_PT / 2; i += 64) ((LAS unsigned*)sl)[i] = 0u;
        CHN_BAR();
        for (int c = 0; c < NIT; ++c) {
            const LAS unsigned char* bs = lds + (c & 1) * CHN_SLOT;
            bf16x8 sfr[4];
#pragma unroll
            for (int ks = 0; ks < 4; ++ks) sfr[ks] = *(const LAS bf16x8*)(sl + (r32 * CHN_PT + 16 * ks + 8 * hi) * 2);
            bf16* sg = (bf16*)(SLOT + ((size_t)chain * NCH + c) * 2048 + vb * 1024);
            f32x16 acc[2]; bf16x8 tr[2][4];
#pragma unroll
            for (int kb = 0; kb < 2; ++kb) {
                const LAS v4u* wp = (const LAS v4u*)(bs + 64 * CHN_PT * 2 + ((vb * 2 + kb) * 64 + lane) * 32);
                const v4u w0 = wp[0], w1 = wp[1];
                acc[kb][0] = bflo(w0.x); acc[kb][1] = bfhi(w0.x); acc[kb][2] = bflo(w0.y); acc[kb][3] = bfhi(w0.y); acc[kb][4] = bflo(w0.z); acc[kb][5] = bfhi(w0.z); acc[kb][6] = bflo(w0.w); acc[kb][7] = bfhi(w0.w);
                acc[kb][8] = bflo(w1.x); acc[kb][9] = bfhi(w1.x); acc[kb][10] = bflo(w1.y); acc[kb][11] = bfhi(w1.y); acc[kb][12] = bflo(w1.z); acc[kb][13] = bfhi(w1.z); acc[kb][14] = bflo(w1.w); acc[kb][15] = bfhi(w1.w);
#pragma unroll
                for (int ks = 0; ks < 4; ++ks) tr[kb][ks] = *(const LAS bf16x8*)(bs + ((32 * kb + r32) * CHN_PT + 16 * ks + 8 * hi) * 2);
            }
#pragma unroll
            for (int ks = 0; ks < 4; ++ks) {
                acc[0] = __builtin_amdgcn_mfma_f32_32x32x16_bf16(tr[0][ks], sfr[ks], acc[0], 0, 0, 0);
                acc[1] = __builtin_amdgcn_mfma_f32_32x32x16_bf16(tr[1][ks], sfr[ks], acc[1], 0, 0, 0); }
#pragma unroll
            for (int kb = 0; kb < 2; ++kb) { storeT(acc[kb], sl, CHN_PT, 0, 32 * kb, r32, hi); storeTg(acc[kb], sg, 64, 0, 32 * kb, r32, hi); }
            CHN_BAR();
        }
    } else {
        for (int c = 0; c < NIT + 1; ++c) CHN_BAR();
    }
}

#undef CHN_BAR
__device__ __forceinline__ void rwkv_out_item(int unit, const unsigned* SLOT, const bf16* RRT, const bf16* G2T, const bf16* VCG, const float* BONUS, const bf16* Z, const bf16* L,
                                              const float* mu, const float* lnw, const float* lnb, bf16* Omix, int lane) {
    const int chain = unit >> 7, c = unit & 127, b = chain >> 4, h = chain & 15, r32 = lane & 31, hi = lane >> 5;
    const int t = b * SEQ + c * CH + r32;
    f32x16 o[2]; zero16(o[0]); zero16(o[1]);
    if (c > 0) {
        bf16x8 rr[4];
#pragma unroll
        for (int ks = 0; ks < 4; ++ks) rr[ks] = *(const GAS bf16x8*)(RRT + (size_t)unit * 2048 + r32 * 64 + 16 * ks + 8 * hi);
#pragma unroll
        for (int vb = 0; vb < 2; ++vb) { const bf16* sg = (const bf16*)(SLOT + (size_t)(unit - 1) * 2048 + vb * 1024);
#pragma unroll
            for (int ks = 0; ks < 4; ++ks) o[vb] = __builtin_amdgcn_mfma_f32_32x32x16_bf16(*(const GAS bf16x8*)(sg + r32 * 64 + 16 * ks + 8 * hi), rr[ks], o[vb], 0, 0, 0); }
    }
    {   bf16x8 g2[2];
#pragma unroll
        for (int ks = 0; ks < 2; ++ks) g2[ks] = *(const GAS bf16x8*)(G2T + (size_t)unit * 1024 + r32 * 32 + 16 * ks + 8 * hi);
#pragma unroll
        for (int vb = 0; vb < 2; ++vb)
#pragma unroll
            for (int ks = 0; ks < 2; ++ks) o[vb] = __builtin_amdgcn_mfma_f32_32x32x16_bf16(*(const GAS bf16x8*)(VCG + (size_t)unit * 2048 + (32 * vb + r32) * 32 + 16 * ks + 8 * hi), g2[ks], o[vb], 0, 0, 0);
    }
    float s = 0.f;
#pragma unroll
    for (int r = 0; r < 16; ++r) s += o[0][r] + o[1][r];
    s += __shfl_xor(s, 32);
    const float mean = s * (1.f / 64.f); float q = 0.f;
#pragma unroll
    for (int r = 0; r < 16; ++r) { o[0][r] -= mean; o[1][r] -= mean; q += o[0][r] * o[0][r] + o[1][r] * o[1][r]; }
    q += __shfl_xor(q, 32);
    const float rstd = __builtin_amdgcn_rsqf(q * (1.f / 64.f) + GN_EPS);
    const float bon = BONUS[(size_t)t * RH + h];
    const bool first = (t % SEQ) == 0;
#pragma unroll
    for (int vb = 0; vb < 2; ++vb)
#pragma unroll
        for (int g = 0; g < 4; ++g) { const int c4 = h * 64 + 32 * vb + 8 * g + 4 * hi;
            const f32x4 lw4 = *(const GAS f32x4*)(lnw + c4), lb4 = *(const GAS f32x4*)(lnb + c4), mu4 = *(const GAS f32x4*)(mu + 2048 + c4);
            const v2u vcw = *(const GAS v2u*)(Z + (size_t)t * ZW + Z_V + c4);
            v2u vpw = {0u, 0u}; if (!first) vpw = *(const GAS v2u*)(Z + (size_t)t * ZW - ZW + Z_V + c4);
            const v2u gw = *(const GAS v2u*)(L + (size_t)t * LW + 2048 + c4);
            const float vc[4] = {bflo(vcw.x), bfhi(vcw.x), bflo(vcw.y), bfhi(vcw.y)}, vp[4] = {bflo(vpw.x), bfhi(vpw.x), bflo(vpw.y), bfhi(vpw.y)}, gg[4] = {bflo(gw.x), bfhi(gw.x), bflo(gw.y), bfhi(gw.y)};
            float y[4];
#pragma unroll
            for (int e = 0; e < 4; ++e) { const float v = vc[e] + (vp[e] - vc[e]) * mu4[e]; y[e] = (o[vb][4 * g + e] * rstd * lw4[e] + lb4[e] + bon * v) * gg[e]; }
            v2u ow; ow.x = pk2(y[0], y[1]); ow.y = pk2(y[2], y[3]);
            *(GAS v2u*)(Omix + (size_t)t * 2048 + 1024 + c4) = ow; }
}
}


#define WIN ((bf16*)(ws + WS_WIN))
#define WKPE ((bf16*)(ws + WS_WKPE))
#define KPEP ((float*)(ws + WS_KPEP))
#define WQB ((bf16*)(ws + WS_WQB))
#define WKVB ((bf16*)(ws + WS_WKVB))
#define WLORA ((bf16*)(ws + WS_WLORA))
#define WOUT ((bf16*)(ws + WS_WOUT))
#define WPG ((bf16*)(ws + WS_WPG))
#define WPP ((bf16*)(ws + WS_WPP))
#define WGU ((bf16*)(ws + WS_WGU))
#define WD ((bf16*)(ws + WS_WD))
#define WD2 ((bf16*)(ws + WS_WD2))
#define H ((bf16*)(ws + WS_H))
#define U ((bf16*)(ws + WS_U))
#define Zb ((bf16*)(ws + WS_Z))
#define AQ ((bf16*)(ws + WS_AQ))
#define AKV ((bf16*)(ws + WS_AKV))
#define AL ((bf16*)(ws + WS_AL))
#define QRAW ((bf16*)(ws + WS_QRAW))
#define KVRAW ((bf16*)(ws + WS_KVRAW))
#define LORA ((bf16*)(ws + WS_LORA))
#define QH ((bf16*)(ws + WS_QH))
#define KH ((bf16*)(ws + WS_KH))
#define VT ((bf16*)(ws + WS_VT))
#define OMIX ((bf16*)(ws + WS_OMIX))
#define TRT ((bf16*)(ws + WS_TRT))
#define OTMP ((bf16*)(ws + WS_OTMP))
#define AST ((f32x2*)(ws + WS_AST))
#define SLOT ((unsigned*)(ws + WS_SLOT))
#define RRT ((bf16*)out)
#define G2T ((bf16*)out + (size_t)8 * 1024 * 1024)
#define VCG ((bf16*)(ws + WS_VCG))
#define BONUS ((float*)(ws + WS_BONUS))
#define PB ((bf16*)(ws + WS_PB))
#define PPLE ((float*)(ws + WS_PPLE))
#define ROPE ((f32x2*)(ws + WS_ROPE))
#define SS0 ((float*)(ws + WS_CTL) + CW_SS)
#define SS1 (SS0 + T)
#define SS2 (SS0 + 2 * T)
#define SS3 (SS0 + 3 * T)
__global__ void __launch_bounds__(NTHR, 2) mk_fwd(Args args) {
    extern __shared__ __attribute__((aligned(16))) unsigned char lds_raw[];
    LAS unsigned char* lds = (LAS unsigned char*)lds_raw;
    volatile LAS unsigned* MISC = (volatile LAS unsigned*)(lds + MISC_OFF);
    const int tid = threadIdx.x, lane = tid & 63, wave = __builtin_amdgcn_readfirstlane(tid >> 6);
    const int G = gridDim.x, bx = blockIdx.x, vcu = (G % 8 == 0) ? (bx % 8) * (G / 8) + bx / 8 : bx;
    unsigned char* ws = args.ws;
    gu32* ctl = (gu32*)(ws + WS_CTL);
    for (int u = tid; u < (LDS_BYTES - LDSCTL_OFF) / 4; u += NTHR) ((LAS unsigned*)(lds + LDSCTL_OFF))[u] = 0u;
    __syncthreads();
    XcdBarrier bar; bar.bar = (unsigned*)(ctl + CW_BAR); bar.x = 0; bar.st = nullptr;
    if (N_LAUNCHES == 1) bar = xcd_barrier_post((unsigned*)(ctl + CW_BAR), MISC + 8);
#define GRID_BAR() do { if (N_LAUNCHES == 1) xcd_barrier(bar); } while (0)
    const int lo = args.ph_lo, hi = args.ph_hi;
#define IN(k) (lo <= (k) && (k) < hi)
#define BOTH(k) (IN(k) && IN((k) + 1))
    const int gw = vcu * NWAVES + wave, NGW = G * NWAVES;
    const float* x = args.in[0]; float* out = args.out;
    LAS float* scr = (LAS float*)(lds + RING_OFF + wave * 16384);

    if (IN(0)) {
        int base = 0;
        run_job(mk_job(args.in[3], args.in[4], args.in[2], WGU, DM, FF, 2 * FF, DM, 0, 1), gw, NGW, base, scr, lane);
        run_job(mk_job(args.in[7], nullptr, args.in[6], WIN, DM, ZW, ZW, DM, 0, 0, 4160, 0, 768, 64), gw, NGW, base, scr, lane);
        run_job(mk_job(args.in[7], nullptr, args.in[6], WKPE, DM, 64, 256, DM, 0, 0, 4160, 768), gw, NGW, base, scr, lane);
        run_job(mk_job(args.in[5], nullptr, nullptr, WD, FF, DM, DM, FF, 0, 0), gw, NGW, base, scr, lane);
        for (int e = gw * 64 + lane; e < SEQ * 32; e += NGW * 64) { const int s = e >> 5, i = e & 31;
            const float inv_freq = __builtin_amdgcn_exp2f(-(float)i * (13.287712379549449f / 32.0f));
            float rev = ((float)s * inv_freq) * 0.15915494309189535f; rev -= floorf(rev);
            f32x2 cs; cs.x = __builtin_amdgcn_cosf(rev); cs.y = __builtin_amdgcn_sinf(rev); ROPE[e] = cs; }
        xb_pass(x, H, SS0, gw, NGW, lane);
        if (BOTH(0)) GRID_BAR();
    }
    if (IN(1)) {
        pg8::Gemm g{H, WGU, T, 2 * FF, DM}; pg8::StaticOrder S; S.init(T, 2 * FF, G, bx);
        pg8::EpiSwiGLU E{U, FF, SS0};
        pg8::gemm_phase<pg8::EpiSwiGLU, pg8::StaticOrder, true, true>(lds + RING_OFF, g, S, E);
        if (bx >= (G >> 1)) { int base = 0;
            const int gw2 = (bx - (G >> 1)) * NWAVES + wave, ngw2 = (G - (G >> 1)) * NWAVES;
            run_job(mk_job(args.in[25], nullptr, nullptr, WOUT, DM, DM, DM, DM, 0, 0), gw2, ngw2, base, scr, lane);
            run_job(mk_job(args.in[31], nullptr, args.in[30], WPG, DM, DM, DM, DM, 0, 0), gw2, ngw2, base, scr, lane);
            run_job(mk_job(args.in[9], nullptr, args.in[8], WQB, QL, 1536, 1536, QL, 0, 0), gw2, ngw2, base, scr, lane);
            run_job(mk_job(args.in[11], nullptr, args.in[10], WKVB, KVL, 2048, 2048, KVL, 0, 0), gw2, ngw2, base, scr, lane);
            run_job(mk_job(args.in[16], nullptr, nullptr, WLORA, 64, 1024, 1024, 256, 0, 0), gw2, ngw2, base, scr, lane);
            run_job(mk_job(args.in[18], nullptr, nullptr, WLORA + (size_t)1024 * 256, 64, 1024, 1024, 256, 64, 0), gw2, ngw2, base, scr, lane);
            run_job(mk_job(args.in[19], nullptr, nullptr, WLORA + (size_t)2048 * 256, 128, 1024, 1024, 256, 128, 0), gw2, ngw2, base, scr, lane);
            run_job(mk_job(args.in[32], nullptr, nullptr, WPP, PLE, DM, DM, PLE, 0, 0), gw2, ngw2, base, scr, lane);
            { const float* p = args.in[1];
              for (int e = gw2 * 64 + lane; e < T * PLE / 4; e += ngw2 * 64) { const f32x4 v = *(const GAS f32x4*)(p + (size_t)e * 4); v2u o; o.x = pk2(v.x, v.y); o.y = pk2(v.z, v.w); *(GAS v2u*)(PB + (size_t)e * 4) = o; } }
 }
        if (BOTH(1)) GRID_BAR();
    }
    if (IN(2)) {
        pg8::Gemm g{U, WD, T, DM, FF}; pg8::StaticOrder S; S.init(T, DM, G, bx);
        pg8::EpiRes<false> E{x, DM, 0.5f, H, SS1};
        pg8::gemm_phase<pg8::EpiRes<false>, pg8::StaticOrder, false, true>(lds + RING_OFF, g, S, E);
        if (IN(2) && IN(4)) GRID_BAR();
    }
    if (IN(4)) {
        pg8::Gemm g{H, WIN, T, ZW, DM}; pg8::StaticOrder S; S.init(T, ZW, G, bx);
        pg8::EpiBf16 E{Zb, ZW, SS1};
        pg8::gemm_phase<pg8::EpiBf16, pg8::StaticOrder, true, true>(lds + RING_OFF, g, S, E);
        if (BOTH(4)) GRID_BAR();
    }
    if (IN(5)) {
        for (int t = gw; t < T; t += NGW) prep_a_row(t, Zb, args.in[14], AQ, AKV, AL, lane);
        if (BOTH(5)) GRID_BAR();
    }
    if (IN(6)) {
        {   pg8::Gemm g{AQ, WQB, T, 1536, QL}; pg8::StaticOrder S; S.init(T, 1536, G, bx); pg8::EpiBf16 E{QRAW, 1536, nullptr};
            pg8::gemm_phase<pg8::EpiBf16, pg8::StaticOrder, true, true>(lds + RING_OFF, g, S, E); }
        {   pg8::Gemm g{AKV, WKVB, T, 2048, KVL}; pg8::StaticOrder S; S.init(T, 2048, G, (bx + 192) % G); pg8::EpiBf16 E{KVRAW, 2048, nullptr};
            pg8::gemm_phase<pg8::EpiBf16, pg8::StaticOrder, true, true>(lds + RING_OFF, g, S, E); }
        {   pg8::Gemm g{AL, WLORA, T, LW, 256}; pg8::StaticOrder S; S.init(T, LW, G, (bx + 64) % G); pg8::EpiBf16 E{LORA, LW, nullptr};
            pg8::gemm_phase<pg8::EpiBf16, pg8::StaticOrder, true, true>(lds + RING_OFF, g, S, E); }
        __syncthreads();
        for (int task = (vcu + 64) % G; task < T / 32; task += G) kpe_task(task, H, WKPE, SS1, KPEP, lds, tid);
        if (BOTH(6)) GRID_BAR();
    }
    if (IN(7)) {
        if (wave < ck::UNITS_PER_WG) {
            ck::Bat B0, B1; unsigned short qr, qk, qv; const int NU = 32 * ck::NCH, st = ck::UNITS_PER_WG * G; int u = vcu * ck::UNITS_PER_WG + wave;
            if (u < NU) ck::preload(u, Zb, LORA, B0, B1, qr, qk, qv, lane);
            for (; u < NU; u += st)
                ck::chunk_pre(u, Zb, LORA, args.in[14], args.in[15], args.in[17], args.in[20], args.in[21], args.in[22], BONUS, TRT, SLOT, RRT, G2T, VCG, lds + wave * ck::UNIT_LDS, lane,
                              B0, B1, qr, qk, qv, (u + st < NU) ? u + st : -1);
        } else {
            const int nmw = NWAVES - ck::UNITS_PER_WG;
            for (int task = vcu * nmw + (wave - ck::UNITS_PER_WG); task < 16 * 64 * 8; task += G * nmw)
                mla_prep_task(task, QRAW, KVRAW, args.in[12], args.in[13], ROPE, QH, KH, VT, lane, KPEP);
        }
        if (BOTH(7)) GRID_BAR();
    }
    if (IN(8)) {
        for (int rep = 0; rep < REP(8); ++rep) {
        if (vcu < 32) { ck::rwkv_chain(vcu, TRT, SLOT, lds, tid); __syncthreads(); }
        for (;;) {
            if (tid == 0) MISC[16] = __hip_atomic_fetch_add(ctl + CW_QUEUE + 64 * rep, 1u, RLX_AGENT);
            __syncthreads();
            const unsigned idx = MISC[16];
            __syncthreads();
            if (idx >= 512u) break;
            { const int part = (int)((idx >> 4) & 1u);
              att::attn_unit((int)(idx & 15u), 15 - (int)(idx >> 5), part, QH, KH, VT, part ? OTMP : OMIX, part ? 1024 : 2048, AST + (size_t)part * T * MLA_H, lds); }
        }
        }
        if (BOTH(8)) GRID_BAR();
    }
    if (IN(9)) {
        { int base = 0;
          run_job(mk_job(args.in[27], args.in[28], args.in[26], WGU, DM, FF, 8192, DM, 0, 1, 0, 0, 1 << 30, 0, 0), gw, NGW, base, scr, lane); }
        for (int it = gw; it < T * 2; it += NGW) att::attn_merge_item(it, OMIX, OTMP, AST, lane);
        for (int u = gw; u < 32 * ck::NCH; u += NGW) ck::rwkv_out_item(u, SLOT, RRT, G2T, VCG, BONUS, Zb, LORA, args.in[14], args.in[23], args.in[24], OMIX, lane);
        if (BOTH(9)) GRID_BAR();
    }
    if (IN(10)) {
        { int base = 0;
          run_job(mk_job(args.in[27], args.in[28], args.in[26], WGU, DM, FF, 2 * FF - 8192, DM, 0, 1, 0, 0, 1 << 30, 0, 8192), gw, NGW, base, scr, lane);
          run_job(mk_job(args.in[29], nullptr, nullptr, WD2, FF, DM, 1024, FF, 0, 0, 0, 0, 1 << 30, 0, 0), gw, NGW, base, scr, lane); }
        __syncthreads();
        pg8::Gemm g{OMIX, WOUT, T, DM, DM}; pg8::StaticOrder S; S.init(T, DM, G, bx);
        pg8::EpiRes<true> E{nullptr, DM, 1.0f, H, SS2};
        pg8::gemm_phase<pg8::EpiRes<true>, pg8::StaticOrder, false, true>(lds + RING_OFF, g, S, E);
        if (IN(10) && IN(12)) GRID_BAR();
    }
    if (IN(12)) {
        pg8::Gemm g{H, WGU, T, 2 * FF, DM}; pg8::StaticOrder S; S.init(T, 2 * FF, G, bx);
        pg8::EpiSwiGLU E{U, FF, SS2};
        pg8::gemm_phase<pg8::EpiSwiGLU, pg8::StaticOrder, true, true>(lds + RING_OFF, g, S, E);
        if (bx >= (G >> 1)) { int base = 0; const int hg = G >> 1;
            run_job(mk_job(args.in[29], nullptr, nullptr, WD2, FF, DM, 1024, FF, 0, 0, 0, 0, 1 << 30, 0, 1024), (bx - hg) * NWAVES + wave, (G - hg) * NWAVES, base, scr, lane);
            __syncthreads();
            pg8::Gemm g2{PB, WPP, T, DM, PLE}; pg8::StaticOrder S2; S2.init(T, DM, G - hg, bx - hg); pg8::EpiBf16NP E2{(pg8::bf16_t*)PPLE, DM};
            pg8::gemm_phase<pg8::EpiBf16NP, pg8::StaticOrder, true, true>(lds + RING_OFF, g2, S2, E2); }
        if (BOTH(12)) GRID_BAR();
    }
    if (IN(13)) {
        pg8::Gemm g{U, WD2, T, DM, FF}; pg8::StaticOrder S; S.init(T, DM, G, bx);
        pg8::EpiRes<true> E{nullptr, DM, 0.5f, H, SS3};
        pg8::gemm_phase<pg8::EpiRes<true>, pg8::StaticOrder, false, true>(lds + RING_OFF, g, S, E);
        if (IN(13) && IN(15)) GRID_BAR();
    }
    if (IN(15)) {
        {   pg8::Gemm g{H, WPG, T, DM, DM}; pg8::StaticOrder S; S.init(T, DM, G, bx); pg8::EpiPle E{H, (const pg8::bf16_t*)PPLE, out, DM, SS3};
            pg8::gemm_phase<pg8::EpiPle, pg8::StaticOrder, false, true>(lds + RING_OFF, g, S, E); }
    }
#undef IN
#undef BOTH
#undef GRID_BAR
}

extern "C" void kernel_launch(void* const* d_in, const int* in_sizes, int n_in, void* d_out, int out_size, void* d_ws, size_t ws_size, hipStream_t stream) {
    static int grid = 0;
    if (grid == 0) {
        if (n_in != 33 || out_size != T * DM || ws_size < WS_END) { fprintf(stderr, "kernel_launch: unexpected shapes (n_in %d, out %d, ws %zu, need %zu)\n", n_in, out_size, ws_size, (size_t)WS_END); grid = -1; return; }
        int dev = 0, cus = 0, per_cu = 0;
        if (hipGetDevice(&dev) != hipSuccess || hipDeviceGetAttribute(&cus, hipDeviceAttributeMultiprocessorCount, dev) != hipSuccess) { grid = -1; return; }
        if (hipFuncSetAttribute((const void*)mk_fwd, hipFuncAttributeMaxDynamicSharedMemorySize, LDS_BYTES) != hipSuccess) { fprintf(stderr, "kernel_launch: hipFuncSetAttribute failed\n"); grid = -1; return; }
        if (hipOccupancyMaxActiveBlocksPerMultiprocessor(&per_cu, (const void*)mk_fwd, NTHR, LDS_BYTES) != hipSuccess || per_cu < 1) { fprintf(stderr, "kernel_launch: occupancy query says %d blocks per CU\n", per_cu); (void)hipGetLastError(); grid = -1; return; }
        grid = cus;
        fprintf(stderr, "kernel_launch: grid %d, per_cu %d, ws %zu\n", grid, per_cu, ws_size);
    }
    if (grid < 0) return;
    (void)hipMemsetAsync((char*)d_ws + WS_CTL, 0, CTL_ZERO_BYTES, stream);
    Args a{};
    for (int i = 0; i < 33; ++i) a.in[i] = (const float*)d_in[i];
    a.out = (float*)d_out; a.ws = (unsigned char*)d_ws;
    for (int li = 0; li < N_LAUNCHES; ++li) {
        a.ph_lo = (N_LAUNCHES == 1) ? 0 : li; a.ph_hi = (N_LAUNCHES == 1) ? NPH : li + 1;
        hipLaunchKernelGGL(mk_fwd, dim3(grid), dim3(NTHR), LDS_BYTES, stream, a);
    }
}
```

Baseline: 1.692 ms.

## Widen epilogue stores, rebalance attention units, move weight transposes earlier

```diff
diff --git a/kernel.hip b/kernel.hip
--- a/kernel.hip
+++ b/kernel.hip
@@ -97,51 +97,50 @@
     bf16_t* O; int ldc; const float* ss;
     __device__ __forceinline__ void prefetch(PG8_LAS unsigned char* slot, const Unit& u, int wr, int lane) const { pf_rows_lds(slot, ss, u.pm * BM + wr * 64, lane); }
     __device__ __forceinline__ void operator()(const f32x4 (&acc)[2][2][4][2], const Unit& u, int wr, int wc, int fr, int fq, const PG8_LAS unsigned char* slot) const {
-        const int row0 = u.pm * BM + wr * 64 + fr, hid0 = u.pn * 128 + wc * 16 + 4 * fq;
+        const int row0 = u.pm * BM + wr * 64 + fr, hid0 = u.pn * 128 + wc * 32 + 8 * fq;
         float rs8[2][4];
         rstd8_lds(rs8, slot, ss, fr);
 #pragma unroll
         for (int ai = 0; ai < 2; ++ai)
 #pragma unroll
-            for (int m = 0; m < 4; ++m) { const int row = row0 + ai * HALF + m * 16; const float rs = rs8[ai][m]; bf16_t* rowp = O + (size_t)row * ldc + hid0;
-#pragma unroll
-                for (int bj = 0; bj < 2; ++bj) { const f32x4 g = acc[ai][bj][m][0] * rs, up = acc[ai][bj][m][1] * rs; float o[4];
-#pragma unroll
-                    for (int e = 0; e < 4; ++e) o[e] = g[e] * up[e] * fast_sigmoid(g[e]);
-                    u32x2 w; w.x = cvt_pk_bf16(o[0], o[1]); w.y = cvt_pk_bf16(o[2], o[3]);
-                    *(u32x2*)(rowp + bj * 64) = w; } }
+            for (int m = 0; m < 4; ++m) { const int row = row0 + ai * HALF + m * 16; const float rs = rs8[ai][m]; bf16_t* rowp = O + (size_t)row * ldc + hid0; float o[8];
+#pragma unroll
+                for (int n = 0; n < 2; ++n) { const f32x4 g = acc[ai][0][m][n] * rs, up = acc[ai][1][m][n] * rs;
+#pragma unroll
+                    for (int e = 0; e < 4; ++e) o[4 * n + e] = g[e] * up[e] * fast_sigmoid(g[e]); }
+                u32x4 w; w.x = cvt_pk_bf16(o[0], o[1]); w.y = cvt_pk_bf16(o[2], o[3]); w.z = cvt_pk_bf16(o[4], o[5]); w.w = cvt_pk_bf16(o[6], o[7]);
+                *(u32x4*)rowp = w; }
     }
 };
 __device__ __forceinline__ f32x4 bf4_to_f32(const u32x2 w) { f32x4 r; r[0] = __builtin_bit_cast(float, w.x << 16); r[1] = __builtin_bit_cast(float, w.x & 0xffff0000u); r[2] = __builtin_bit_cast(float, w.y << 16); r[3] = __builtin_bit_cast(float, w.y & 0xffff0000u); return r; }
+__device__ __forceinline__ void bf8_to_f32(const u32x4 w, f32x4& lo, f32x4& hi) {
+    lo[0] = __builtin_bit_cast(float, w.x << 16); lo[1] = __builtin_bit_cast(float, w.x & 0xffff0000u); lo[2] = __builtin_bit_cast(float, w.y << 16); lo[3] = __builtin_bit_cast(float, w.y & 0xffff0000u);
+    hi[0] = __builtin_bit_cast(float, w.z << 16); hi[1] = __builtin_bit_cast(float, w.z & 0xffff0000u); hi[2] = __builtin_bit_cast(float, w.w << 16); hi[3] = __builtin_bit_cast(float, w.w & 0xffff0000u);
+}
 template <bool RB>
 struct EpiRes {
-    static constexpr bool PERM = false, AFTER_DRAIN = false, PF = false;
+    static constexpr bool PERM = true, AFTER_DRAIN = false, PF = false;
     const float* resid; int ldc; float scale; bf16_t* xb; float* ss_out;
     __device__ __forceinline__ void operator()(const f32x4 (&acc)[2][2][4][2], const Unit& u, int wr, int wc, int fr, int fq) const {
-        const int row0 = u.pm * BM + wr * 64 + fr, col0 = u.pn * BM + wc * 32 + 4 * fq;
+        const int row0 = u.pm * BM + wr * 64 + fr, col0 = u.pn * BM + wc * 32 + 8 * fq;
         const float* const resid_ = resid; bf16_t* const xb_ = xb; float* const ss_ = ss_out; const float scale_ = scale; const int ldc_ = ldc;
-        f32x4 rs[2][2][2]; u32x2 rb[2][2][2];
-#pragma unroll
-        for (int bj = 0; bj < 2; ++bj)
-#pragma unroll
-            for (int n = 0; n < 2; ++n) { const size_t o0 = (size_t)row0 * ldc_ + col0 + bj * HALF + n * 16;
-                if constexpr (RB) rb[0][bj][n] = *(const u32x2*)(xb_ + o0); else rs[0][bj][n] = *(const f32x4*)(resid_ + o0); }
+        f32x4 rs[2][2][2]; u32x4 rb[2][2];
+#pragma unroll
+        for (int bj = 0; bj < 2; ++bj) { const size_t o0 = (size_t)row0 * ldc_ + col0 + bj * HALF;
+            if constexpr (RB) rb[0][bj] = *(const u32x4*)(xb_ + o0); else { rs[0][bj][0] = *(const f32x4*)(resid_ + o0); rs[0][bj][1] = *(const f32x4*)(resid_ + o0 + 4); } }
 #pragma unroll
         for (int gi = 0; gi < 8; ++gi) { const int ai = gi >> 2, m = gi & 3; const int row = row0 + ai * HALF + m * 16; const size_t off = (size_t)row * ldc_ + col0;
             if (gi < 7) { const size_t offn = (size_t)(row0 + ((gi + 1) >> 2) * HALF + ((gi + 1) & 3) * 16) * ldc_ + col0;
 #pragma unroll
-                for (int bj = 0; bj < 2; ++bj)
-#pragma unroll
-                    for (int n = 0; n < 2; ++n) { if constexpr (RB) rb[(gi + 1) & 1][bj][n] = *(const u32x2*)(xb_ + offn + bj * HALF + n * 16); else rs[(gi + 1) & 1][bj][n] = *(const f32x4*)(resid_ + offn + bj * HALF + n * 16); } }
+                for (int bj = 0; bj < 2; ++bj) { if constexpr (RB) rb[(gi + 1) & 1][bj] = *(const u32x4*)(xb_ + offn + bj * HALF);
+                    else { rs[(gi + 1) & 1][bj][0] = *(const f32x4*)(resid_ + offn + bj * HALF); rs[(gi + 1) & 1][bj][1] = *(const f32x4*)(resid_ + offn + bj * HALF + 4); } } }
             float q = 0.f;
 #pragma unroll
-            for (int bj = 0; bj < 2; ++bj)
-#pragma unroll
-                for (int n = 0; n < 2; ++n) { f32x4 r; if constexpr (RB) r = bf4_to_f32(rb[gi & 1][bj][n]); else r = rs[gi & 1][bj][n];
-                    const f32x4 o = r + acc[ai][bj][m][n] * scale_;
-                    u32x2 w; w.x = cvt_pk_bf16(o[0], o[1]); w.y = cvt_pk_bf16(o[2], o[3]);
-                    *(u32x2*)(xb_ + off + bj * HALF + n * 16) = w;
-                    q += (o[0] * o[0] + o[1] * o[1]) + (o[2] * o[2] + o[3] * o[3]); }
+            for (int bj = 0; bj < 2; ++bj) { f32x4 r0, r1; if constexpr (RB) bf8_to_f32(rb[gi & 1][bj], r0, r1); else { r0 = rs[gi & 1][bj][0]; r1 = rs[gi & 1][bj][1]; }
+                const f32x4 o0 = r0 + acc[ai][bj][m][0] * scale_, o1 = r1 + acc[ai][bj][m][1] * scale_;
+                u32x4 w; w.x = cvt_pk_bf16(o0[0], o0[1]); w.y = cvt_pk_bf16(o0[2], o0[3]); w.z = cvt_pk_bf16(o1[0], o1[1]); w.w = cvt_pk_bf16(o1[2], o1[3]);
+                *(u32x4*)(xb_ + off + bj * HALF) = w;
+                q += ((o0[0] * o0[0] + o0[1] * o0[1]) + (o0[2] * o0[2] + o0[3] * o0[3])) + ((o1[0] * o1[0] + o1[1] * o1[1]) + (o1[2] * o1[2] + o1[3] * o1[3])); }
             q += __shfl_xor(q, 16); q += __shfl_xor(q, 32);
             if (fq == 0) __hip_atomic_fetch_add((__attribute__((address_space(1))) float*)(ss_ + row), q, __ATOMIC_RELAXED, __HIP_MEMORY_SCOPE_AGENT);
             asm volatile("" ::: "memory"); }
@@ -175,42 +174,26 @@
                     for (int n = 0; n < 2; ++n) *(f32x4*)(rowp + bj * HALF + n * 16) = acc[ai][bj][m][n]; }
     }
 };
-struct EpiBf16NP {
-    static constexpr bool PERM = false, AFTER_DRAIN = false, PF = false;
-    bf16_t* C; int ldc;
-    __device__ __forceinline__ void operator()(const f32x4 (&acc)[2][2][4][2], const Unit& u, int wr, int wc, int fr, int fq) const {
-        const int row0 = u.pm * BM + wr * 64 + fr, col0 = u.pn * BM + wc * 32 + 4 * fq;
-#pragma unroll
-        for (int ai = 0; ai < 2; ++ai)
-#pragma unroll
-            for (int m = 0; m < 4; ++m) { bf16_t* rowp = C + (size_t)(row0 + ai * HALF + m * 16) * ldc + col0;
-#pragma unroll
-                for (int bj = 0; bj < 2; ++bj)
-#pragma unroll
-                    for (int n = 0; n < 2; ++n) { const f32x4 v = acc[ai][bj][m][n]; u32x2 w; w.x = cvt_pk_bf16(v[0], v[1]); w.y = cvt_pk_bf16(v[2], v[3]); *(u32x2*)(rowp + bj * HALF + n * 16) = w; } }
-    }
-};
 struct EpiPle {
-    static constexpr bool PERM = false, AFTER_DRAIN = false, PF = false;
+    static constexpr bool PERM = true, AFTER_DRAIN = false, PF = false;
     const bf16_t* x; const bf16_t* P; float* out; int ldc; const float* ss;
     __device__ __forceinline__ void operator()(const f32x4 (&acc)[2][2][4][2], const Unit& u, int wr, int wc, int fr, int fq) const {
-        const int row0 = u.pm * BM + wr * 64 + fr, col0 = u.pn * BM + wc * 32 + 4 * fq;
+        const int row0 = u.pm * BM + wr * 64 + fr, col0 = u.pn * BM + wc * 32 + 8 * fq;
         const bf16_t* const x_ = x; const bf16_t* const P_ = P; float* const out_ = out; const int ldc_ = ldc;
         float rs8[2][4];
         load_rstd8(rs8, ss, row0);
-        u32x2 xs[2][2], ps[2][2];
-#pragma unroll
-        for (int n = 0; n < 2; ++n) { xs[0][n] = *(const u32x2*)(x_ + (size_t)row0 * ldc_ + col0 + n * 16); ps[0][n] = *(const u32x2*)(P_ + (size_t)row0 * ldc_ + col0 + n * 16); }
+        u32x4 xs[2], ps[2];
+        xs[0] = *(const u32x4*)(x_ + (size_t)row0 * ldc_ + col0); ps[0] = *(const u32x4*)(P_ + (size_t)row0 * ldc_ + col0);
 #pragma unroll
         for (int st = 0; st < 16; ++st) { const int ai = st >> 3, m = (st >> 1) & 3, bj = st & 1; const size_t off = (size_t)(row0 + ai * HALF + m * 16) * ldc_ + col0 + bj * HALF; const float rsd = rs8[ai][m];
             if (st < 15) { const int s2 = st + 1; const size_t offn = (size_t)(row0 + (s2 >> 3) * HALF + ((s2 >> 1) & 3) * 16) * ldc_ + col0 + (s2 & 1) * HALF;
-#pragma unroll
-                for (int n = 0; n < 2; ++n) { xs[s2 & 1][n] = *(const u32x2*)(x_ + offn + n * 16); ps[s2 & 1][n] = *(const u32x2*)(P_ + offn + n * 16); } }
-#pragma unroll
-            for (int n = 0; n < 2; ++n) { const f32x4 xv = bf4_to_f32(xs[st & 1][n]), pv = bf4_to_f32(ps[st & 1][n]); f32x4 o;
-#pragma unroll
-                for (int e = 0; e < 4; ++e) o[e] = xv[e] + fast_sigmoid(acc[ai][bj][m][n][e] * rsd) * pv[e];
-                *(f32x4*)(out_ + off + n * 16) = o; }
+                xs[s2 & 1] = *(const u32x4*)(x_ + offn); ps[s2 & 1] = *(const u32x4*)(P_ + offn); }
+            f32x4 xv[2], pv[2]; bf8_to_f32(xs[st & 1], xv[0], xv[1]); bf8_to_f32(ps[st & 1], pv[0], pv[1]);
+#pragma unroll
+            for (int n = 0; n < 2; ++n) { f32x4 o;
+#pragma unroll
+                for (int e = 0; e < 4; ++e) o[e] = xv[n][e] + fast_sigmoid(acc[ai][bj][m][n][e] * rsd) * pv[n][e];
+                *(f32x4*)(out_ + off + n * 4) = o; }
             asm volatile("" ::: "memory"); }
     }
 };
@@ -498,7 +481,7 @@
     const int nblk = j.NP / 32, kb = item / nblk, nb = item % nblk, k0 = 64 * kb, n0 = j.nlo + 32 * nb;
     const int g = lane & 7, kc = lane >> 3, np = n0 + 4 * g, kk = k0 + 8 * kc;
     const float* W = j.W0; int col = np + j.coff + (np >= j.skip_at ? j.skip_by : 0); bool nvalid = np < j.N;
-    if (j.mode == 1) { const int i = np & 7, jj = np >> 3; const ptrdiff_t dW = j.W1 - j.W0; W = j.W0 + ((i < 4) ? (ptrdiff_t)0 : dW); col = 4 * jj; nvalid = true; }
+    if (j.mode == 1) { const int r = np & 255, pn = np >> 8; const ptrdiff_t dW = j.W1 - j.W0; W = j.W0 + ((r < 128) ? (ptrdiff_t)0 : dW); col = 128 * pn + (r & 127); nvalid = true; }
 #pragma unroll
     for (int i = 0; i < 8; ++i) {
         const int k = kk + i - j.koff;
@@ -515,6 +498,22 @@
 }
 __device__ __forceinline__ WJob mk_job(const float* W0, const float* W1, const float* gain, bf16* dst, int K, int N, int NP, int KD, int koff, int mode, int LDN = 0, int coff = 0, int skip_at = 1 << 30, int skip_by = 0, int nlo = 0) {
     WJob j; j.W0 = W0; j.W1 = W1; j.gain = gain; j.dst = dst; j.K = K; j.N = N; j.NP = NP; j.KD = KD; j.koff = koff; j.mode = mode; j.LDN = LDN ? LDN : N; j.coff = coff; j.skip_at = skip_at; j.skip_by = skip_by; j.nlo = nlo; return j;
+}
+__device__ __forceinline__ void run_job4(const WJob& j, int gw, int NGW, int& base, int lane) {
+    const int n = job_items(j);
+    int first = (gw - base) % NGW; if (first < 0) first += NGW;
+    for (int it = first; it < n; it += 4 * NGW) {
+        f32x4 va[8], vb[8], vc[8], vd[8]; bf16 *db = nullptr, *dc = nullptr, *dd = nullptr; const bool hb = it + NGW < n, hc = it + 2 * NGW < n, hd = it + 3 * NGW < n;
+        bf16* da = tr_load(j, it, lane, va);
+        if (hb) db = tr_load(j, it + NGW, lane, vb);
+        if (hc) dc = tr_load(j, it + 2 * NGW, lane, vc);
+        if (hd) dd = tr_load(j, it + 3 * NGW, lane, vd);
+        tr_store(j, va, da);
+        if (hb) tr_store(j, vb, db);
+        if (hc) tr_store(j, vc, dc);
+        if (hd) tr_store(j, vd, dd);
+    }
+    base = (base + n) % NGW;
 }
 __device__ __forceinline__ void run_job(const WJob& j, int gw, int NGW, int& base, LAS float* scr, int lane) {
     const int n = job_items(j);
@@ -566,10 +565,17 @@
     }
 }
 
-__device__ __forceinline__ void prep_a_row(int t, const bf16* Z, const float* mu, bf16* AQ, bf16* AKV, bf16* AL, int lane) {
+struct PrepRow { v4u q; v2u kv, lc, lp; };
+__device__ __forceinline__ void prep_load(PrepRow& r, int t, const bf16* Z, int lane) {
     const bf16* zr = Z + (size_t)t * ZW;
-    {
-        const v4u w = *(const GAS v4u*)(zr + lane * 8);
+    r.q = *(const GAS v4u*)(zr + lane * 8);
+    r.kv = *(const GAS v2u*)(zr + QL + lane * 4);
+    r.lc = *(const GAS v2u*)(zr + Z_LORA + lane * 4);
+    r.lp.x = 0u; r.lp.y = 0u;
+    if ((t % SEQ) != 0) r.lp = *(const GAS v2u*)(zr - ZW + Z_LORA + lane * 4);
+}
+__device__ __forceinline__ void prep_finish(const PrepRow& r, int t, const f32x4 m4, bf16* AQ, bf16* AKV, bf16* AL, int lane) {
+    {   const v4u w = r.q;
         float x[8] = {bflo(w.x), bfhi(w.x), bflo(w.y), bfhi(w.y), bflo(w.z), bfhi(w.z), bflo(w.w), bfhi(w.w)};
         float s = 0.f;
 #pragma unroll
@@ -578,8 +584,7 @@
         v4u o; o.x = pk2(x[0] * rstd, x[1] * rstd); o.y = pk2(x[2] * rstd, x[3] * rstd); o.z = pk2(x[4] * rstd, x[5] * rstd); o.w = pk2(x[6] * rstd, x[7] * rstd);
         *(GAS v4u*)(AQ + (size_t)t * QL + lane * 8) = o;
     }
-    {
-        const v2u w = *(const GAS v2u*)(zr + QL + lane * 4);
+    {   const v2u w = r.kv;
         float x[4] = {bflo(w.x), bfhi(w.x), bflo(w.y), bfhi(w.y)};
         const float s = (x[0] * x[0] + x[1] * x[1]) + (x[2] * x[2] + x[3] * x[3]);
         const float rstd = 1.0f / sqrtf(wave_sum(s) * (1.f / KVL) + EPS);
@@ -587,18 +592,15 @@
         *(GAS v2u*)(AKV + (size_t)t * KVL + lane * 4) = o;
     }
     {
-        const v2u w = *(const GAS v2u*)(zr + Z_LORA + lane * 4);
-        v2u wp; wp.x = 0u; wp.y = 0u;
-        if ((t % SEQ) != 0) wp = *(const GAS v2u*)(zr - ZW + Z_LORA + lane * 4);
-        const f32x4 m4 = *(const GAS f32x4*)(mu + (Z_LORA - Z_R) + lane * 4);
+        const v2u w = r.lc, wp = r.lp;
         float c[4] = {bflo(w.x), bfhi(w.x), bflo(w.y), bfhi(w.y)}, p[4] = {bflo(wp.x), bfhi(wp.x), bflo(wp.y), bfhi(wp.y)}, o[4];
 #pragma unroll
         for (int e = 0; e < 4; ++e) { const float zs = c[e] + (p[e] - c[e]) * m4[e];
-            float r;
-            if (lane < 16) r = 1.0f - 2.0f * __builtin_amdgcn_rcpf(__builtin_amdgcn_exp2f(2.8853900817779268f * zs) + 1.0f);
-            else if (lane < 32) r = zs;
-            else r = sigmoidf_(zs);
-            o[e] = r; }
+            float rr;
+            if (lane < 16) rr = 1.0f - 2.0f * __builtin_amdgcn_rcpf(__builtin_amdgcn_exp2f(2.8853900817779268f * zs) + 1.0f);
+            else if (lane < 32) rr = zs;
+            else rr = sigmoidf_(zs);
+            o[e] = rr; }
         v2u ow; ow.x = pk2(o[0], o[1]); ow.y = pk2(o[2], o[3]);
         *(GAS v2u*)(AL + (size_t)t * 256 + lane * 4) = ow;
     }
@@ -644,18 +646,19 @@
                                               bf16* Qh, bf16* Kh, bf16* Vt, int lane, const float* KPEP) {
     const int ws = task & 7, tile = (task >> 3) & 63, bh = task >> 9, b = bh >> 3, h = bh & 7;
     const float qg0 = qn[lane], qg1 = qn[64 + lane], qg2 = qn[128 + lane], kg0 = kn[lane], kg1 = kn[64 + lane], kg2 = kn[128 + lane];
-    unsigned short qx[8][3], kx[8][2], vx[8][2]; float kpe[8];
+    unsigned short qx[8][3], kx[8][2], vx[8][2]; float kpe[8]; f32x2 cs8[8];
 #pragma unroll
     for (int i = 0; i < 8; ++i) { const int t = b * SEQ + tile * 64 + ws * 8 + i;
         const bf16* qr = QRAW + (size_t)t * 1536 + h * QKH; const bf16* kr = KVRAW + (size_t)t * 2048 + h * 256;
         qx[i][0] = qr[lane]; qx[i][1] = qr[64 + lane]; qx[i][2] = qr[128 + lane];
         kx[i][0] = kr[lane]; kx[i][1] = kr[64 + lane];
         kpe[i] = KPEP[(size_t)t * 64 + lane];
-        vx[i][0] = kr[128 + lane]; vx[i][1] = kr[192 + lane]; }
+        vx[i][0] = kr[128 + lane]; vx[i][1] = kr[192 + lane];
+        cs8[i] = rope[(tile * 64 + ws * 8 + i) * 32 + (lane & 31)]; }
 #pragma unroll
     for (int i = 0; i < 8; ++i) {
         const int kl = ws * 8 + i, s = tile * 64 + kl;
-        const f32x2 cs = rope[s * 32 + (lane & 31)];
+        const f32x2 cs = cs8[i];
         const float sgn = (lane < 32) ? -1.0f : 1.0f;
         {   float x0 = bf2f(qx[i][0]), x1 = bf2f(qx[i][1]), x2 = bf2f(qx[i][2]);
             const float rstd = __builtin_amdgcn_rsqf(wave_sum_dpp(x0 * x0 + x1 * x1 + x2 * x2) * (1.f / QKH) + EPS);
@@ -683,17 +686,25 @@
 }
 
 namespace att {
+constexpr int ATT_SPLIT_QB = 6, ATT_UNITS = 26 * 16;
+__device__ __forceinline__ unsigned att_entry(unsigned e) {
+    constexpr unsigned long long t0 = 0x3c2c3d2d3e2e3f2full, t1 = 0x0439293a2a053b2bull, t2 = 0x0236260337273828ull, t3 = 0x0000000000000001ull;
+    const unsigned long long t = (e < 8u) ? t0 : (e < 16u) ? t1 : (e < 24u) ? t2 : t3;
+    return (unsigned)(t >> (8u * (e & 7u))) & 0xffu;
+}
+constexpr int OPITCH_B = 272;
 constexpr int KROW = 400, VROW = 144, KT = 64 * KROW, VTB = 128 * VROW, BUFB = KT + VTB, WSF_OFF = 2 * BUFB;
 static_assert(WSF_OFF + 8 * 32 * 4 <= RING_BYTES, "attention LDS");
+static_assert(8 * 32 * OPITCH_B <= WSF_OFF, "attention O staging");
 static_assert(RING_OFF + pg8::STAGE_BYTES + 8 * 512 <= LDSCTL_OFF, "GEMM epilogue prefetch slots");
 __device__ __forceinline__ int crow(int r, int hi) { return (r & 3) + 8 * (r >> 2) + 4 * hi; }
 __device__ __forceinline__ bf16x8 pack8(const f32x16& p, int b0) {
     v4u w; w.x = pg8::cvt_pk_bf16(p[b0], p[b0 + 1]); w.y = pg8::cvt_pk_bf16(p[b0 + 2], p[b0 + 3]); w.z = pg8::cvt_pk_bf16(p[b0 + 4], p[b0 + 5]); w.w = pg8::cvt_pk_bf16(p[b0 + 6], p[b0 + 7]);
     return __builtin_bit_cast(bf16x8, w);
 }
-__device__ __forceinline__ void attn_unit(int bh, int qb, int part, const bf16* Qh, const bf16* Kh, const bf16* Vt, bf16* Odst, int opitch, f32x2* ST, LAS unsigned char* lds) {
+__device__ __forceinline__ void attn_unit(int bh, int qb, int part, int np, const bf16* Qh, const bf16* Kh, const bf16* Vt, bf16* Odst, int opitch, f32x2* ST, LAS unsigned char* lds) {
     const int tid = threadIdx.x, lane = tid & 63, wid = __builtin_amdgcn_readfirstlane(tid >> 6), r32 = lane & 31, hi = lane >> 5;
-    const int b = bh >> 3, h = bh & 7, NTP = 2 * (qb + 1);
+    const int b = bh >> 3, h = bh & 7, NTP = (np == 2) ? 2 * (qb + 1) : 4 * (qb + 1);
     const char* Kg = (const char*)(Kh + (size_t)bh * SEQ * QKH);
     const char* Vg = (const char*)(Vt + (size_t)bh * 64 * 8192);
     const int q0 = qb * 256 + wid * 32;
@@ -725,8 +736,8 @@
         for (int r = 0; r < 16; ++r) o[d][r] = 0.f;
     LAS float* wsf = (LAS float*)(lds + WSF_OFF) + wid * 32;
     for (int it = 0; it < NTP; ++it) {
-        const int j = 2 * it + part;
-        if (it + 1 < NTP) ATT_LOAD(j + 2);
+        const int j = np * it + part;
+        if (it + 1 < NTP) ATT_LOAD(j + np);
         const int k0 = j * 64;
         if (k0 <= q0) {
             const LAS unsigned char* kb = lds + (it & 1) * BUFB; const LAS unsigned char* vb = kb + KT;
@@ -787,13 +798,19 @@
     const float inv = (l > 0.f) ? 1.0f / l : 0.f;
     if (hi == 0) { wsf[r32] = inv; ST[((size_t)(b * SEQ) + q0 + r32) * MLA_H + h] = (f32x2){m, l}; }
     LDS_WAIT();
-    bf16* ob = Odst + ((size_t)(b * SEQ) + q0) * opitch + h * VH + r32;
+    LAS unsigned char* og = lds + wid * (32 * OPITCH_B);
 #pragma unroll
     for (int g = 0; g < 4; ++g) { const f32x4 a4 = *(const LAS f32x4*)(wsf + 8 * g + 4 * hi);
 #pragma unroll
         for (int e = 0; e < 4; ++e) { const int row = crow(4 * g + e, hi);
 #pragma unroll
-            for (int d = 0; d < 4; ++d) ob[(size_t)row * opitch + 32 * d] = (bf16)f2bf(o[d][4 * g + e] * a4[e]); } }
+            for (int d = 0; d < 4; ++d) *(LAS unsigned short*)(og + row * OPITCH_B + (32 * d + r32) * 2) = f2bf(o[d][4 * g + e] * a4[e]); } }
+    LDS_WAIT();
+    bf16* ob = Odst + ((size_t)(b * SEQ) + q0) * opitch + h * VH;
+#pragma unroll
+    for (int i = 0; i < 8; ++i) { const int c = lane + 64 * i, row = c >> 4, cc = c & 15;
+        const v4u v = *(const LAS v4u*)(og + row * OPITCH_B + cc * 16);
+        *(GAS v4u*)(ob + (size_t)row * opitch + cc * 8) = v; }
     LDS_WAIT();
 }
 __device__ __forceinline__ void attn_merge_item(int item, bf16* Omix, const bf16* OTMP, const f32x2* ST, int lane) {
@@ -807,6 +824,21 @@
     v4u o; o.x = pk2(w0 * bflo(a.x) + w1 * bflo(bq.x), w0 * bfhi(a.x) + w1 * bfhi(bq.x)); o.y = pk2(w0 * bflo(a.y) + w1 * bflo(bq.y), w0 * bfhi(a.y) + w1 * bfhi(bq.y));
     o.z = pk2(w0 * bflo(a.z) + w1 * bflo(bq.z), w0 * bfhi(a.z) + w1 * bfhi(bq.z)); o.w = pk2(w0 * bflo(a.w) + w1 * bflo(bq.w), w0 * bfhi(a.w) + w1 * bfhi(bq.w));
     *(GAS v4u*)op = o;
+}
+__device__ __forceinline__ void attn_merge4(int base, int stride, int nvalid, bf16* Omix, const bf16* OTMP, const f32x2* ST, int lane) {
+    f32x2 s0[4], s1[4]; v4u a[4], bq[4];
+#pragma unroll
+    for (int i = 0; i < 4; ++i) { const int item = (i < nvalid) ? base + i * stride : base; const int t = item >> 1, h = (item & 1) * 4 + (lane >> 4), dd = (lane & 15) * 8;
+        s0[i] = ST[(size_t)t * MLA_H + h]; s1[i] = ST[(size_t)(T + t) * MLA_H + h];
+        a[i] = *(const GAS v4u*)(Omix + (size_t)t * 2048 + h * VH + dd); bq[i] = *(const GAS v4u*)(OTMP + (size_t)t * 1024 + h * VH + dd); }
+#pragma unroll
+    for (int i = 0; i < 4; ++i) if (i < nvalid && (((base + i * stride) >> 1) % SEQ) >= ATT_SPLIT_QB * 256) { const int item = base + i * stride; const int t = item >> 1, h = (item & 1) * 4 + (lane >> 4), dd = (lane & 15) * 8;
+        const float M = fmaxf(s0[i].x, s1[i].x);
+        float w0 = s0[i].y * __builtin_amdgcn_exp2f(s0[i].x - M), w1 = s1[i].y * __builtin_amdgcn_exp2f(s1[i].x - M);
+        const float inv = __builtin_amdgcn_rcpf(w0 + w1); w0 *= inv; w1 *= inv;
+        v4u o; o.x = pk2(w0 * bflo(a[i].x) + w1 * bflo(bq[i].x), w0 * bfhi(a[i].x) + w1 * bfhi(bq[i].x)); o.y = pk2(w0 * bflo(a[i].y) + w1 * bflo(bq[i].y), w0 * bfhi(a[i].y) + w1 * bfhi(bq[i].y));
+        o.z = pk2(w0 * bflo(a[i].z) + w1 * bflo(bq[i].z), w0 * bfhi(a[i].z) + w1 * bfhi(bq[i].z)); o.w = pk2(w0 * bflo(a[i].w) + w1 * bflo(bq[i].w), w0 * bfhi(a[i].w) + w1 * bfhi(bq[i].w));
+        *(GAS v4u*)(Omix + (size_t)t * 2048 + h * VH + dd) = o; }
 }
 }
 
@@ -1101,19 +1133,23 @@
     const float bon = BONUS[(size_t)t * RH + h];
     const bool first = (t % SEQ) == 0;
 #pragma unroll
-    for (int vb = 0; vb < 2; ++vb)
+    for (int vb = 0; vb < 2; ++vb) {
+        f32x4 lw4[4], lb4[4], mu4[4]; v2u vcw[4], vpw[4], gw[4];
 #pragma unroll
         for (int g = 0; g < 4; ++g) { const int c4 = h * 64 + 32 * vb + 8 * g + 4 * hi;
-            const f32x4 lw4 = *(const GAS f32x4*)(lnw + c4), lb4 = *(const GAS f32x4*)(lnb + c4), mu4 = *(const GAS f32x4*)(mu + 2048 + c4);
-            const v2u vcw = *(const GAS v2u*)(Z + (size_t)t * ZW + Z_V + c4);
-            v2u vpw = {0u, 0u}; if (!first) vpw = *(const GAS v2u*)(Z + (size_t)t * ZW - ZW + Z_V + c4);
-            const v2u gw = *(const GAS v2u*)(L + (size_t)t * LW + 2048 + c4);
-            const float vc[4] = {bflo(vcw.x), bfhi(vcw.x), bflo(vcw.y), bfhi(vcw.y)}, vp[4] = {bflo(vpw.x), bfhi(vpw.x), bflo(vpw.y), bfhi(vpw.y)}, gg[4] = {bflo(gw.x), bfhi(gw.x), bflo(gw.y), bfhi(gw.y)};
+            lw4[g] = *(const GAS f32x4*)(lnw + c4); lb4[g] = *(const GAS f32x4*)(lnb + c4); mu4[g] = *(const GAS f32x4*)(mu + 2048 + c4);
+            vcw[g] = *(const GAS v2u*)(Z + (size_t)t * ZW + Z_V + c4);
+            vpw[g].x = 0u; vpw[g].y = 0u; if (!first) vpw[g] = *(const GAS v2u*)(Z + (size_t)t * ZW - ZW + Z_V + c4);
+            gw[g] = *(const GAS v2u*)(L + (size_t)t * LW + 2048 + c4); }
+#pragma unroll
+        for (int g = 0; g < 4; ++g) { const int c4 = h * 64 + 32 * vb + 8 * g + 4 * hi;
+            const float vc[4] = {bflo(vcw[g].x), bfhi(vcw[g].x), bflo(vcw[g].y), bfhi(vcw[g].y)}, vp[4] = {bflo(vpw[g].x), bfhi(vpw[g].x), bflo(vpw[g].y), bfhi(vpw[g].y)}, gg[4] = {bflo(gw[g].x), bfhi(gw[g].x), bflo(gw[g].y), bfhi(gw[g].y)};
             float y[4];
 #pragma unroll
-            for (int e = 0; e < 4; ++e) { const float v = vc[e] + (vp[e] - vc[e]) * mu4[e]; y[e] = (o[vb][4 * g + e] * rstd * lw4[e] + lb4[e] + bon * v) * gg[e]; }
+            for (int e = 0; e < 4; ++e) { const float v = vc[e] + (vp[e] - vc[e]) * mu4[g][e]; y[e] = (o[vb][4 * g + e] * rstd * lw4[g][e] + lb4[g][e] + bon * v) * gg[e]; }
             v2u ow; ow.x = pk2(y[0], y[1]); ow.y = pk2(y[2], y[3]);
             *(GAS v2u*)(Omix + (size_t)t * 2048 + 1024 + c4) = ow; }
+    }
 }
 }
 
@@ -1146,7 +1182,7 @@
 #define TRT ((bf16*)(ws + WS_TRT))
 #define OTMP ((bf16*)(ws + WS_OTMP))
 #define AST ((f32x2*)(ws + WS_AST))
-#define SLOT ((unsigned*)(ws + WS_SLOT))
+#define SLOT ((unsigned*)((char*)out + 24 * MiB))
 #define RRT ((bf16*)out)
 #define G2T ((bf16*)out + (size_t)8 * 1024 * 1024)
 #define VCG ((bf16*)(ws + WS_VCG))
@@ -1223,7 +1259,10 @@
         if (BOTH(4)) GRID_BAR();
     }
     if (IN(5)) {
-        for (int t = gw; t < T; t += NGW) prep_a_row(t, Zb, args.in[14], AQ, AKV, AL, lane);
+        { const f32x4 m4 = *(const GAS f32x4*)(args.in[14] + (Z_LORA - Z_R) + lane * 4);
+          for (int t = gw; t < T; t += 2 * NGW) { const int t2 = t + NGW; const bool hb = t2 < T; PrepRow ra, rb;
+              prep_load(ra, t, Zb, lane); if (hb) prep_load(rb, t2, Zb, lane);
+              prep_finish(ra, t, m4, AQ, AKV, AL, lane); if (hb) prep_finish(rb, t2, m4, AQ, AKV, AL, lane); } }
         if (BOTH(5)) GRID_BAR();
     }
     if (IN(6)) {
@@ -1234,7 +1273,10 @@
         {   pg8::Gemm g{AL, WLORA, T, LW, 256}; pg8::StaticOrder S; S.init(T, LW, G, (bx + 64) % G); pg8::EpiBf16 E{LORA, LW, nullptr};
             pg8::gemm_phase<pg8::EpiBf16, pg8::StaticOrder, true, true>(lds + RING_OFF, g, S, E); }
         __syncthreads();
-        for (int task = (vcu + 64) % G; task < T / 32; task += G) kpe_task(task, H, WKPE, SS1, KPEP, lds, tid);
+        if (G == 256) {
+            if (bx >= 192) { kpe_task(2 * (bx - 192), H, WKPE, SS1, KPEP, lds, tid); kpe_task(2 * (bx - 192) + 1, H, WKPE, SS1, KPEP, lds, tid); }
+            else if (bx >= 64) kpe_task(128 + (bx - 64), H, WKPE, SS1, KPEP, lds, tid);
+        } else for (int task = (vcu + 64) % G; task < T / 32; task += G) kpe_task(task, H, WKPE, SS1, KPEP, lds, tid);
         if (BOTH(6)) GRID_BAR();
     }
     if (IN(7)) {
@@ -1248,6 +1290,9 @@
             const int nmw = NWAVES - ck::UNITS_PER_WG;
             for (int task = vcu * nmw + (wave - ck::UNITS_PER_WG); task < 16 * 64 * 8; task += G * nmw)
                 mla_prep_task(task, QRAW, KVRAW, args.in[12], args.in[13], ROPE, QH, KH, VT, lane, KPEP);
+            { int base = 0;
+              run_job4(mk_job(args.in[29], nullptr, nullptr, WD2, FF, DM, 1024, FF, 0, 0, 0, 0, 1 << 30, 0, 0), vcu * nmw + (wave - ck::UNITS_PER_WG), G * nmw, base, lane);
+              run_job4(mk_job(args.in[27], args.in[28], args.in[26], WGU, DM, FF, 2 * FF - 8192, DM, 0, 1, 0, 0, 1 << 30, 0, 8192), vcu * nmw + (wave - ck::UNITS_PER_WG), G * nmw, base, lane); }
         }
         if (BOTH(7)) GRID_BAR();
     }
@@ -1259,9 +1304,9 @@
             __syncthreads();
             const unsigned idx = MISC[16];
             __syncthreads();
-            if (idx >= 512u) break;
-            { const int part = (int)((idx >> 4) & 1u);
-              att::attn_unit((int)(idx & 15u), 15 - (int)(idx >> 5), part, QH, KH, VT, part ? OTMP : OMIX, part ? 1024 : 2048, AST + (size_t)part * T * MLA_H, lds); }
+            if (idx >= (unsigned)att::ATT_UNITS) break;
+            { const unsigned en = att::att_entry(idx >> 4); const int part = (int)((en >> 4) & 1u), np = (en & 32u) ? 2 : 1;
+              att::attn_unit((int)(idx & 15u), (int)(en & 15u), part, np, QH, KH, VT, part ? OTMP : OMIX, part ? 1024 : 2048, AST + (size_t)part * T * MLA_H, lds); }
         }
         }
         if (BOTH(8)) GRID_BAR();
@@ -1269,15 +1314,12 @@
     if (IN(9)) {
         { int base = 0;
           run_job(mk_job(args.in[27], args.in[28], args.in[26], WGU, DM, FF, 8192, DM, 0, 1, 0, 0, 1 << 30, 0, 0), gw, NGW, base, scr, lane); }
-        for (int it = gw; it < T * 2; it += NGW) att::attn_merge_item(it, OMIX, OTMP, AST, lane);
+        for (int it = gw; it < T * 2; it += 4 * NGW) { const int left = (T * 2 - it + NGW - 1) / NGW; att::attn_merge4(it, NGW, left < 4 ? left : 4, OMIX, OTMP, AST, lane); }
         for (int u = gw; u < 32 * ck::NCH; u += NGW) ck::rwkv_out_item(u, SLOT, RRT, G2T, VCG, BONUS, Zb, LORA, args.in[14], args.in[23], args.in[24], OMIX, lane);
         if (BOTH(9)) GRID_BAR();
     }
     if (IN(10)) {
-        { int base = 0;
-          run_job(mk_job(args.in[27], args.in[28], args.in[26], WGU, DM, FF, 2 * FF - 8192, DM, 0, 1, 0, 0, 1 << 30, 0, 8192), gw, NGW, base, scr, lane);
-          run_job(mk_job(args.in[29], nullptr, nullptr, WD2, FF, DM, 1024, FF, 0, 0, 0, 0, 1 << 30, 0, 0), gw, NGW, base, scr, lane); }
-        __syncthreads();
+
         pg8::Gemm g{OMIX, WOUT, T, DM, DM}; pg8::StaticOrder S; S.init(T, DM, G, bx);
         pg8::EpiRes<true> E{nullptr, DM, 1.0f, H, SS2};
         pg8::gemm_phase<pg8::EpiRes<true>, pg8::StaticOrder, false, true>(lds + RING_OFF, g, S, E);
@@ -1290,8 +1332,8 @@
         if (bx >= (G >> 1)) { int base = 0; const int hg = G >> 1;
             run_job(mk_job(args.in[29], nullptr, nullptr, WD2, FF, DM, 1024, FF, 0, 0, 0, 0, 1 << 30, 0, 1024), (bx - hg) * NWAVES + wave, (G - hg) * NWAVES, base, scr, lane);
             __syncthreads();
-            pg8::Gemm g2{PB, WPP, T, DM, PLE}; pg8::StaticOrder S2; S2.init(T, DM, G - hg, bx - hg); pg8::EpiBf16NP E2{(pg8::bf16_t*)PPLE, DM};
-            pg8::gemm_phase<pg8::EpiBf16NP, pg8::StaticOrder, true, true>(lds + RING_OFF, g2, S2, E2); }
+            pg8::Gemm g2{PB, WPP, T, DM, PLE}; pg8::StaticOrder S2; S2.init(T, DM, G - hg, bx - hg); pg8::EpiBf16 E2{(pg8::bf16_t*)PPLE, DM, nullptr};
+            pg8::gemm_phase<pg8::EpiBf16, pg8::StaticOrder, true, true>(lds + RING_OFF, g2, S2, E2); }
         if (BOTH(12)) GRID_BAR();
     }
     if (IN(13)) {
```

Measured after the change: 1.643 ms. -2.9%, faster.
